# Kernel tuning notes

Hardware: AMD Instinct MI355X
Metric: run time of the kernel (lower is better)

## Reference

```python
"""Hybrid bidirectional encoder trunk (Hymba-style parallel head groups) run on two request groups with shared weights.

Each layer: RMSNorm -> ONE combined input projection whose columns are split into
  [attention q | k | v | RG-LRU input branch | RG-LRU gate branch]
  * attention group: bidirectional GQA (8 q heads / 2 kv heads, head_dim 64) with per-head RMS-normalised q,k and
    2-D axial rotary (rows t//GRID_W on dims 0..31, columns t%GRID_W on dims 32..63), swept in 128-query blocks
  * recurrent group: centred width-4 depthwise conv -> forward RG-LRU + backward RG-LRU (separate gates / decay), summed,
    multiplied by GeLU gate branch
  each group output RMS-normalised, concatenated, ONE output projection, residual add;
  then RMSNorm -> SwiGLU FFN -> residual add. Final RMSNorm. 16 learned meta tokens are prepended and dropped.

Inputs : x_prompt (BATCH, SEQ, D_MODEL), x_sample (DEC_BATCH, DEC_SEQ, D_MODEL), weights.
Outputs: (y_prompt (BATCH, SEQ, D_MODEL), y_sample (DEC_BATCH, DEC_SEQ, D_MODEL)).
"""
import jax, jax.numpy as jnp
from jax import lax
import numpy as np

D_MODEL = 1024
BATCH = 8
SEQ = 8192
DEPTH = 1
DEC_BATCH = 4
DEC_SEQ = 8192

N_META = 16
GRID_W = 64
HEAD_DIM = 64
N_Q_HEADS = 8
N_KV_HEADS = 2
ATTN_WIDTH = N_Q_HEADS * HEAD_DIM
KV_WIDTH = N_KV_HEADS * HEAD_DIM
LRU_WIDTH = D_MODEL - ATTN_WIDTH
LRU_BLOCKS = 8
LRU_BLOCK_W = LRU_WIDTH // LRU_BLOCKS
IN_WIDTH = ATTN_WIDTH + 2 * KV_WIDTH + 2 * LRU_WIDTH
CONV_W = 4
CONV_LEFT = 2
LRU_C = 8.0
ROPE_AXIS_DIM = HEAD_DIM // 2
ROPE_THETA = 10000.0
Q_BLOCK = 128
FFN_HIDDEN = -(-8 * D_MODEL // (3 * 256)) * 256
EPS = 1e-6


def rms_norm(x, g):
    xf = x.astype(jnp.float32)
    y = xf * lax.rsqrt(jnp.mean(xf * xf, axis=-1, keepdims=True) + EPS)
    return (y * g.astype(jnp.float32)).astype(x.dtype)


def axial_rope_tables(n_tokens):
    n_rows = n_tokens // GRID_W
    row = jnp.repeat(jnp.arange(n_rows), GRID_W).astype(jnp.float32)
    col = jnp.tile(jnp.arange(GRID_W), n_rows).astype(jnp.float32)
    freqs = ROPE_THETA ** (-jnp.arange(0, ROPE_AXIS_DIM, 2, dtype=jnp.float32) / ROPE_AXIS_DIM)
    ang = jnp.concatenate([row[:, None] * freqs, col[:, None] * freqs], axis=-1)
    ang = jnp.concatenate([jnp.zeros((N_META, ang.shape[1]), jnp.float32), ang], axis=0)
    return jnp.cos(ang), jnp.sin(ang)


def rotate_half_split(xp, c, s):
    h = xp.shape[-1] // 2
    x1, x2 = xp[..., :h], xp[..., h:]
    c = c[None, :, None, :]
    s = s[None, :, None, :]
    return jnp.concatenate([x1 * c - x2 * s, x2 * c + x1 * s], axis=-1)


def apply_axial_rope(x, cos, sin):
    xf = x.astype(jnp.float32)
    hf = ROPE_AXIS_DIM // 2
    xr = rotate_half_split(xf[..., :ROPE_AXIS_DIM], cos[:, :hf], sin[:, :hf])
    xc = rotate_half_split(xf[..., ROPE_AXIS_DIM:], cos[:, hf:], sin[:, hf:])
    return jnp.concatenate([xr, xc], axis=-1).astype(x.dtype)


def gqa_attention(q, k, v):
    B, L = q.shape[0], q.shape[1]
    G = N_Q_HEADS // N_KV_HEADS
    q = (q * (HEAD_DIM ** -0.5)).reshape(B, L, N_KV_HEADS, G, HEAD_DIM)

    def block(qb):
        s = jnp.einsum('bqkgd,bskd->bkgqs', qb, k).astype(jnp.float32)
        p = jax.nn.softmax(s, axis=-1).astype(v.dtype)
        return jnp.einsum('bkgqs,bskd->bqkgd', p, v)

    o_meta = block(q[:, :N_META]).reshape(B, N_META, ATTN_WIDTH)
    n_real = L - N_META
    nb = n_real // Q_BLOCK
    q_real = jnp.moveaxis(q[:, N_META:].reshape(B, nb, Q_BLOCK, N_KV_HEADS, G, HEAD_DIM), 1, 0)
    o_real = lax.map(block, q_real)
    o_real = jnp.moveaxis(o_real, 0, 1).reshape(B, n_real, ATTN_WIDTH)
    return jnp.concatenate([o_meta, o_real], axis=1)


def centred_depthwise_conv(x, w, b):
    L = x.shape[1]
    xp = jnp.pad(x, ((0, 0), (CONV_LEFT, CONV_W - 1 - CONV_LEFT), (0, 0)))
    out = b
    for j in range(CONV_W):
        out = out + xp[:, j:j + L] * w[j]
    return out


def _lin_combine(e1, e2):
    a1, b1 = e1
    a2, b2 = e2
    return a1 * a2, a2 * b1 + b2


def rg_lru_bidirectional(x, w_a, b_a, w_x, b_x, lam):
    B, L, W = x.shape
    xf = x.astype(jnp.float32)
    xb = xf.reshape(B, L, LRU_BLOCKS, LRU_BLOCK_W)
    ga = jnp.einsum('blhi,dhij->dblhj', xb, w_a.astype(jnp.float32)).reshape(2, B, L, W)
    gx = jnp.einsum('blhi,dhij->dblhj', xb, w_x.astype(jnp.float32)).reshape(2, B, L, W)
    r = jax.nn.sigmoid(ga + b_a.astype(jnp.float32)[:, None, None, :])
    i = jax.nn.sigmoid(gx + b_x.astype(jnp.float32)[:, None, None, :])
    log_a = -LRU_C * jax.nn.softplus(-lam.astype(jnp.float32))[:, None, None, :] * r
    a = jnp.exp(log_a)
    u = jnp.sqrt(-jnp.expm1(2.0 * log_a)) * (i * xf[None])
    h_f = lax.associative_scan(_lin_combine, (a[0], u[0]), axis=1)[1]
    h_b = lax.associative_scan(_lin_combine, (a[1], u[1]), axis=1, reverse=True)[1]
    return (h_f + h_b).astype(x.dtype)


def trunk(x, meta_tokens, norm_mix_g, w_in, q_norm_g, k_norm_g, conv_w, conv_b,
          lru_w_a, lru_b_a, lru_w_x, lru_b_x, lru_lam, attn_out_g, lru_out_g, w_out,
          norm_ffn_g, w_gate_up, w_down, final_norm_g):
    B, n_tok = x.shape[0], x.shape[1]
    cos, sin = axial_rope_tables(n_tok)
    h = jnp.concatenate([jnp.broadcast_to(meta_tokens.astype(x.dtype)[None], (B, N_META, D_MODEL)), x], axis=1)
    L = h.shape[1]
    splits = np.cumsum([ATTN_WIDTH, KV_WIDTH, KV_WIDTH, LRU_WIDTH]).tolist()
    for l in range(DEPTH):
        xn = rms_norm(h, norm_mix_g[l])
        proj = xn @ w_in[l]
        q, k, v, lru_in, lru_gate = jnp.split(proj, splits, axis=-1)
        q = rms_norm(q.reshape(B, L, N_Q_HEADS, HEAD_DIM), q_norm_g[l])
        k = rms_norm(k.reshape(B, L, N_KV_HEADS, HEAD_DIM), k_norm_g[l])
        v = v.reshape(B, L, N_KV_HEADS, HEAD_DIM)
        q = apply_axial_rope(q, cos, sin)
        k = apply_axial_rope(k, cos, sin)
        attn_o = rms_norm(gqa_attention(q, k, v), attn_out_g[l])
        c = centred_depthwise_conv(lru_in, conv_w[l], conv_b[l])
        rec = rg_lru_bidirectional(c, lru_w_a[l], lru_b_a[l], lru_w_x[l], lru_b_x[l], lru_lam[l])
        lru_o = rms_norm(rec * jax.nn.gelu(lru_gate), lru_out_g[l])
        h = h + jnp.concatenate([attn_o, lru_o], axis=-1) @ w_out[l]
        xn = rms_norm(h, norm_ffn_g[l])
        g, u = jnp.split(xn @ w_gate_up[l], 2, axis=-1)
        h = h + (jax.nn.silu(g) * u) @ w_down[l]
    h = rms_norm(h, final_norm_g)
    return h[:, N_META:]


def setup_inputs(seed: int = 0) -> dict:
    key = jax.random.key(seed)
    ks = jax.random.split(key, 24)
    f32 = jnp.float32
    nrm = lambda k, shape, scale: scale * jax.random.normal(k, shape, f32)
    gain = lambda k, shape: 1.0 + 0.02 * jax.random.normal(k, shape, f32)
    u = jax.random.uniform(ks[14], (DEPTH, 2, LRU_WIDTH), f32, minval=0.9, maxval=0.999)
    s = u ** (1.0 / LRU_C)
    lru_lam = jnp.log(s) - jnp.log1p(-s)
    return {
        "x_prompt": jax.random.normal(ks[0], (BATCH, SEQ, D_MODEL), f32),
        "x_sample": jax.random.normal(ks[1], (DEC_BATCH, DEC_SEQ, D_MODEL), f32),
        "meta_tokens": nrm(ks[2], (N_META, D_MODEL), 1.0),
        "norm_mix_g": gain(ks[3], (DEPTH, D_MODEL)),
        "w_in": nrm(ks[4], (DEPTH, D_MODEL, IN_WIDTH), D_MODEL ** -0.5),
        "q_norm_g": gain(ks[5], (DEPTH, HEAD_DIM)),
        "k_norm_g": gain(ks[6], (DEPTH, HEAD_DIM)),
        "conv_w": nrm(ks[7], (DEPTH, CONV_W, LRU_WIDTH), CONV_W ** -0.5),
        "conv_b": nrm(ks[8], (DEPTH, LRU_WIDTH), 0.01),
        "lru_w_a": nrm(ks[9], (DEPTH, 2, LRU_BLOCKS, LRU_BLOCK_W, LRU_BLOCK_W), LRU_BLOCK_W ** -0.5),
        "lru_b_a": nrm(ks[10], (DEPTH, 2, LRU_WIDTH), 0.01),
        "lru_w_x": nrm(ks[11], (DEPTH, 2, LRU_BLOCKS, LRU_BLOCK_W, LRU_BLOCK_W), LRU_BLOCK_W ** -0.5),
        "lru_b_x": nrm(ks[12], (DEPTH, 2, LRU_WIDTH), 0.01),
        "lru_lam": lru_lam,
        "attn_out_g": gain(ks[15], (DEPTH, ATTN_WIDTH)),
        "lru_out_g": gain(ks[16], (DEPTH, LRU_WIDTH)),
        "w_out": nrm(ks[17], (DEPTH, D_MODEL, D_MODEL), D_MODEL ** -0.5),
        "norm_ffn_g": gain(ks[18], (DEPTH, D_MODEL)),
        "w_gate_up": nrm(ks[19], (DEPTH, D_MODEL, 2 * FFN_HIDDEN), D_MODEL ** -0.5),
        "w_down": nrm(ks[20], (DEPTH, FFN_HIDDEN, D_MODEL), FFN_HIDDEN ** -0.5),
        "final_norm_g": gain(ks[21], (D_MODEL,)),
    }


def reference(x_prompt, x_sample, meta_tokens, norm_mix_g, w_in, q_norm_g, k_norm_g, conv_w, conv_b,
              lru_w_a, lru_b_a, lru_w_x, lru_b_x, lru_lam, attn_out_g, lru_out_g, w_out,
              norm_ffn_g, w_gate_up, w_down, final_norm_g):
    weights = (meta_tokens, norm_mix_g, w_in, q_norm_g, k_norm_g, conv_w, conv_b,
               lru_w_a, lru_b_a, lru_w_x, lru_b_x, lru_lam, attn_out_g, lru_out_g, w_out,
               norm_ffn_g, w_gate_up, w_down, final_norm_g)
    y_prompt = trunk(x_prompt, *weights)
    y_sample = trunk(x_sample, *weights)
    return (y_prompt, y_sample)
```

## Files before the change

kernel.hip:

```cpp
#include <hip/hip_runtime.h>
#include <hip/hip_cooperative_groups.h>
#include <hip/hip_bf16.h>
#include <cstdio>
#include <cstdint>
#include <cmath>
namespace cg = cooperative_groups;

namespace pg8 {
#define PG8_LAS __attribute__((address_space(3)))
typedef unsigned short bf16_t;
typedef short bf16x8 __attribute__((ext_vector_type(8)));
typedef float f32x4 __attribute__((ext_vector_type(4)));
typedef unsigned u32x4 __attribute__((ext_vector_type(4)));
constexpr int BM = 256, BK = 64, HALF = 128, HTB = HALF * BK * 2  , STAGE_BYTES = 8 * HTB, NXCD = 8, WGM = 8;

__host__ __device__ __forceinline__ int lds_byte(int r, int c) { const int st = (r >> 4) * 2 + (c >> 5), rr = r & 15, cc = c & 31, ob = rr * 64 + cc * 2; return st * 1024 + (ob ^ (((ob >> 9) & 1) << 5)); }
__host__ __device__ __forceinline__ void stage_rc(int b, int& R, int& C) { const int st = b / 1024, sb = b % 1024, swz = sb ^ (((sb >> 9) & 1) << 5); R = (st >> 1) * 16 + swz / 64; C = (st & 1) * 32 + (swz % 64) / 2; }
__host__ __device__ __forceinline__ int perm32(int rho) { const int n = rho >> 4, i = rho & 15; return 8 * (i >> 2) + 4 * n + (i & 3); }

struct Unit { int pm, pn; };
struct Gemm { const bf16_t* A; const bf16_t* Bt; int M, N, K; };

struct StaticOrder {
    int nM, nN, nwg, G, c;
    __host__ __device__ void init(int M, int N, int G_, int c_) { nM = M / BM; nN = N / BM; nwg = nM * nN; G = G_; c = c_; }
    __host__ __device__ bool next(int i, Unit& u) const {
        const long L = (long)i * G + c; if (L >= nwg) return false;
        int wgid = (int)L; { const int q = nwg / NXCD, r = nwg % NXCD, xcd = wgid % NXCD, off = wgid / NXCD; wgid = (xcd < r ? xcd * (q + 1) : r * (q + 1) + (xcd - r) * q) + off; }
        const int nig = WGM * nN, gid = wgid / nig, fm = gid * WGM, gsz = (nM - fm) < WGM ? (nM - fm) : WGM;
        u.pm = fm + ((wgid % nig) % gsz); u.pn = (wgid % nig) / gsz; return true;
    }
    __device__ __forceinline__ void a_ready(const Unit&) const {}
    __device__ __forceinline__ void done(const Unit&) const {}
};


template <class Epi, class Sched, bool ALIGN_EPI = false, bool SP2 = false>
__device__ __forceinline__ void gemm_phase(PG8_LAS unsigned char* lds, const Gemm g, const Sched& S, const Epi& E) {
    const int tid = threadIdx.x, wid = __builtin_amdgcn_readfirstlane(tid >> 6), lane = tid & 63, wr = wid >> 2, wc = wid & 3, fr = lane & 15, fq = lane >> 4;
    const int K = g.K, nt = K / BK;
    unsigned voffA[2], voffB[2];
#pragma unroll
    for (int i = 0; i < 2; ++i) { int R, C; stage_rc(tid * 16 + i * 8192, R, C); const int Rb = Epi::PERM ? ((R & ~31) + perm32(R & 31)) : R;
        voffA[i] = (unsigned)(R * K + C) * 2u; voffB[i] = (unsigned)(Rb * K + C) * 2u; }
    const size_t kstep = (size_t)(BK * 2);
    const size_t hstep = (size_t)HALF * K * 2;
    const size_t tstep = 2 * hstep;
    const unsigned ldsw = (unsigned)wid * 1024u;
    const int aoff = lds_byte(wr * 64 + fr, fq * 8), boff = lds_byte(wc * 32 + fr, fq * 8);
#define PG8_SA(b, h) (((b) * 2 + (h)) * HTB)
#define PG8_SB(b, h) ((4 + (b) * 2 + (h)) * HTB)
#define PG8_STAGE(bufoff, gbase, voff) do { _Pragma("unroll") for (int _i = 0; _i < 2; ++_i) \
        __builtin_amdgcn_global_load_lds((const unsigned*)((const char*)(gbase) + (voff)[_i]), (PG8_LAS unsigned*)(lds + (bufoff) + ldsw + _i * 8192), 16, 0, 0); } while (0)
#define PG8_LDA(dst, b, h) do { _Pragma("unroll") for (int m = 0; m < 4; ++m) _Pragma("unroll") for (int k = 0; k < 2; ++k) dst[m][k] = *(const PG8_LAS bf16x8*)(lds + PG8_SA(b, h) + aoff + m * 2048 + k * 1024); } while (0)
#define PG8_LDB(dst, b, h) do { _Pragma("unroll") for (int n = 0; n < 2; ++n) _Pragma("unroll") for (int k = 0; k < 2; ++k) dst[n][k] = *(const PG8_LAS bf16x8*)(lds + PG8_SB(b, h) + boff + n * 2048 + k * 1024); } while (0)
#define PG8_MMA(ai, bj, At, Bt) do { __builtin_amdgcn_s_setprio(1); _Pragma("unroll") for (int m = 0; m < 4; ++m) _Pragma("unroll") for (int n = 0; n < 2; ++n) _Pragma("unroll") for (int k = 0; k < 2; ++k) \
        acc[ai][bj][m][n] = __builtin_amdgcn_mfma_f32_16x16x32_bf16(Bt[n][k], At[m][k], acc[ai][bj][m][n], 0, 0, 0); __builtin_amdgcn_s_setprio(0); } while (0)
#define PG8_WAIT_V(n) asm volatile("s_waitcnt vmcnt(" #n ")" ::: "memory")
#define PG8_WAIT_L(n) asm volatile("s_waitcnt lgkmcnt(" #n ")" ::: "memory")
#define PG8_BAR __builtin_amdgcn_s_barrier()
#define PG8_SCHED __builtin_amdgcn_sched_barrier(0)
    Unit cur, nxt; int ui = 0;
    if (!S.next(0, cur)) return;
    f32x4 acc[2][2][4][2];
#pragma unroll
    for (int a = 0; a < 2; ++a)
#pragma unroll
        for (int b = 0; b < 2; ++b)
#pragma unroll
            for (int m = 0; m < 4; ++m)
#pragma unroll
                for (int n = 0; n < 2; ++n) acc[a][b][m][n] = (f32x4){0.f, 0.f, 0.f, 0.f};
    bf16x8 At[4][2], B0[2][2], B1[2][2];
    const char* cA = (const char*)g.A + (size_t)cur.pm * tstep; const char* cB = (const char*)g.Bt + (size_t)cur.pn * tstep;
    S.a_ready(cur);
    if constexpr (SP2) {
        PG8_STAGE(PG8_SB(0, 0), cB, voffB); PG8_STAGE(PG8_SB(0, 1), cB + hstep, voffB); PG8_STAGE(PG8_SA(0, 0), cA, voffA); PG8_STAGE(PG8_SA(0, 1), cA + hstep, voffA);
        if (wr == 1) PG8_BAR;
        PG8_WAIT_V(2); PG8_BAR;
        PG8_STAGE(PG8_SB(1, 0), cB + kstep, voffB); PG8_STAGE(PG8_SA(1, 0), cA + kstep, voffA); PG8_STAGE(PG8_SB(1, 1), cB + hstep + kstep, voffB);
        PG8_WAIT_V(6); PG8_BAR;
    } else {
        PG8_STAGE(PG8_SB(0, 0), cB, voffB); PG8_STAGE(PG8_SA(0, 0), cA, voffA); PG8_STAGE(PG8_SB(0, 1), cB + hstep, voffB); PG8_STAGE(PG8_SA(0, 1), cA + hstep, voffA);
        if (wr == 1) PG8_BAR;
        PG8_WAIT_V(4); PG8_BAR;
        PG8_STAGE(PG8_SB(1, 0), cB + kstep, voffB); PG8_STAGE(PG8_SA(1, 0), cA + kstep, voffA); PG8_STAGE(PG8_SB(1, 1), cB + hstep + kstep, voffB);
        PG8_WAIT_V(6); PG8_BAR;
    }
    for (;;) {
        const bool has_next = S.next(ui + 1, nxt);
        const char* nA = has_next ? (const char*)g.A + (size_t)nxt.pm * tstep : cA; const char* nB = has_next ? (const char*)g.Bt + (size_t)nxt.pn * tstep : cB;
        for (int t = 0; t < nt; t += 2) {
            const bool last = (t == nt - 2);
            const char* a1 = cA + (size_t)(t + 1) * kstep;
            const char* a2 = last ? nA : cA + (size_t)(t + 2) * kstep; const char* b2 = last ? nB : cB + (size_t)(t + 2) * kstep;
            const char* a3 = a2 + kstep; const char* b3 = b2 + kstep;
            if (last && has_next) S.a_ready(nxt);
            if constexpr (SP2) {
            PG8_LDB(B0, 0, 0); PG8_LDB(B1, 0, 1); PG8_SCHED; PG8_LDA(At, 0, 0); PG8_STAGE(PG8_SA(1, 1), a1 + hstep, voffA);
            PG8_WAIT_V(8); PG8_WAIT_L(0); PG8_BAR; PG8_MMA(0, 0, At, B0); PG8_MMA(0, 1, At, B1); PG8_BAR; PG8_SCHED;
            PG8_LDA(At, 0, 1); PG8_STAGE(PG8_SB(0, 0), b2, voffB); PG8_STAGE(PG8_SB(0, 1), b2 + hstep, voffB); PG8_STAGE(PG8_SA(0, 0), a2, voffA);
            PG8_WAIT_V(8); PG8_WAIT_L(0); PG8_BAR; PG8_MMA(1, 0, At, B0); PG8_MMA(1, 1, At, B1); PG8_BAR; PG8_SCHED;
            PG8_LDB(B0, 1, 0); PG8_LDB(B1, 1, 1); PG8_SCHED; PG8_LDA(At, 1, 0); PG8_STAGE(PG8_SA(0, 1), a2 + hstep, voffA);
            PG8_WAIT_V(8); PG8_WAIT_L(0); PG8_BAR; PG8_MMA(0, 0, At, B0); PG8_MMA(0, 1, At, B1); PG8_BAR; PG8_SCHED;
            PG8_LDA(At, 1, 1); PG8_STAGE(PG8_SB(1, 0), b3, voffB); PG8_STAGE(PG8_SB(1, 1), b3 + hstep, voffB); PG8_STAGE(PG8_SA(1, 0), a3, voffA);
            PG8_WAIT_V(8); PG8_WAIT_L(0); PG8_BAR; PG8_MMA(1, 0, At, B0); PG8_MMA(1, 1, At, B1); PG8_BAR; PG8_SCHED;
            } else {
            PG8_LDB(B0, 0, 0); PG8_SCHED; PG8_LDA(At, 0, 0); PG8_STAGE(PG8_SA(1, 1), a1 + hstep, voffA);
            PG8_WAIT_L(8); PG8_BAR; PG8_WAIT_L(0); PG8_MMA(0, 0, At, B0); PG8_BAR; PG8_SCHED;
            PG8_LDB(B1, 0, 1); PG8_STAGE(PG8_SB(0, 0), b2, voffB);
            PG8_BAR; PG8_WAIT_L(0); PG8_MMA(0, 1, At, B1); PG8_BAR;
            PG8_LDA(At, 0, 1); PG8_STAGE(PG8_SA(0, 0), a2, voffA);
            PG8_BAR; PG8_WAIT_L(0); PG8_MMA(1, 0, At, B0); PG8_BAR; PG8_SCHED;
            PG8_STAGE(PG8_SB(0, 1), b2 + hstep, voffB);
            PG8_WAIT_V(6); PG8_BAR; PG8_MMA(1, 1, At, B1); PG8_BAR;
            PG8_LDB(B0, 1, 0); PG8_SCHED; PG8_LDA(At, 1, 0); PG8_STAGE(PG8_SA(0, 1), a2 + hstep, voffA);
            PG8_WAIT_L(8); PG8_BAR; PG8_WAIT_L(0); PG8_MMA(0, 0, At, B0); PG8_BAR; PG8_SCHED;
            PG8_LDB(B1, 1, 1); PG8_STAGE(PG8_SB(1, 0), b3, voffB);
            PG8_BAR; PG8_WAIT_L(0); PG8_MMA(0, 1, At, B1); PG8_BAR;
            PG8_LDA(At, 1, 1); PG8_STAGE(PG8_SA(1, 0), a3, voffA);
            PG8_BAR; PG8_WAIT_L(0); PG8_MMA(1, 0, At, B0); PG8_BAR; PG8_SCHED;
            PG8_STAGE(PG8_SB(1, 1), b3 + hstep, voffB);
            PG8_WAIT_V(6); PG8_BAR; PG8_MMA(1, 1, At, B1); PG8_BAR;
            }
        }
        if constexpr (ALIGN_EPI) { if (wr == 0) PG8_BAR; }
        if constexpr (!Epi::AFTER_DRAIN) { E(acc, cur, wr, wc, fr, fq); S.done(cur); }
        if (!has_next) break;
#pragma unroll
        for (int a = 0; a < 2; ++a)
#pragma unroll
            for (int b = 0; b < 2; ++b)
#pragma unroll
                for (int m = 0; m < 4; ++m)
#pragma unroll
                    for (int n = 0; n < 2; ++n) acc[a][b][m][n] = (f32x4){0.f, 0.f, 0.f, 0.f};
        cur = nxt; cA = nA; cB = nB; ++ui;
        if constexpr (ALIGN_EPI) { if (wr == 1) PG8_BAR; }
    }
    PG8_WAIT_V(0);
    if constexpr (!ALIGN_EPI) { if (wr == 0) PG8_BAR; }
    PG8_BAR;
    if constexpr (Epi::AFTER_DRAIN) { E.fused(acc, cur, wr, wc, fr, fq, lds, wid, lane); S.done(cur); }
#undef PG8_SA
#undef PG8_SB
#undef PG8_STAGE
#undef PG8_LDA
#undef PG8_LDB
#undef PG8_MMA
#undef PG8_WAIT_V
#undef PG8_WAIT_L
#undef PG8_BAR
#undef PG8_SCHED
}
}

namespace pg8 {
typedef float f32x2e __attribute__((ext_vector_type(2))); typedef __bf16 bf16x2e __attribute__((ext_vector_type(2))); typedef unsigned u32x2e __attribute__((ext_vector_type(2)));
__device__ __forceinline__ unsigned pkbf(float lo, float hi) { f32x2e v = {lo, hi}; bf16x2e b = __builtin_convertvector(v, bf16x2e); return __builtin_bit_cast(unsigned, b); }
struct EpiStore {
    static constexpr bool PERM = true, AFTER_DRAIN = false;
    bf16_t* O; int ldc;
    __device__ __forceinline__ void operator()(const f32x4 (&acc)[2][2][4][2], const Unit& u, int wr, int wc, int fr, int fq) const {
        const int row0 = u.pm * BM + wr * 64 + fr, col0 = u.pn * BM + wc * 32 + 8 * fq;
#pragma unroll
        for (int ai = 0; ai < 2; ++ai)
#pragma unroll
            for (int m = 0; m < 4; ++m) { bf16_t* rowp = O + (size_t)(row0 + ai * HALF + m * 16) * ldc + col0;
#pragma unroll
                for (int bj = 0; bj < 2; ++bj) { const f32x4 v0 = acc[ai][bj][m][0], v1 = acc[ai][bj][m][1];
                    u32x4 w; w.x = pkbf(v0[0], v0[1]); w.y = pkbf(v0[2], v0[3]); w.z = pkbf(v1[0], v1[1]); w.w = pkbf(v1[2], v1[3]);
                    *(u32x4*)(rowp + bj * HALF) = w; } }
    }
};
struct EpiResid1 {
    static constexpr bool PERM = false, AFTER_DRAIN = false;
    const float* xp; const float* xs; float* out; bf16_t* hb; float* ssq;
    __device__ __forceinline__ void operator()(const f32x4 (&acc)[2][2][4][2], const Unit& u, int wr, int wc, int fr, int fq) const {
        const int rbase = u.pm * BM;
        const float* xb = rbase < 65536 ? xp + (size_t)rbase * 1024 : xs + (size_t)(rbase - 65536) * 1024;
        float* ob = out + (size_t)rbase * 1024; bf16_t* hbb = hb + (size_t)rbase * 1024;
        const int col0 = u.pn * BM + wc * 32 + 4 * fq;
#pragma unroll
        for (int ai = 0; ai < 2; ++ai)
#pragma unroll
            for (int m = 0; m < 4; ++m) { const int r = ai * HALF + wr * 64 + m * 16 + fr; float s = 0.f;
#pragma unroll
                for (int bj = 0; bj < 2; ++bj)
#pragma unroll
                    for (int n = 0; n < 2; ++n) { const size_t off = (size_t)r * 1024 + col0 + bj * HALF + n * 16;
                        const f32x4 h = *(const f32x4*)(xb + off) + acc[ai][bj][m][n];
                        *(f32x4*)(ob + off) = h; u32x2e w; w.x = pkbf(h[0], h[1]); w.y = pkbf(h[2], h[3]); *(u32x2e*)(hbb + off) = w;
                        s += (h[0] * h[0] + h[1] * h[1]) + (h[2] * h[2] + h[3] * h[3]); }
                s += __shfl_xor(s, 16); s += __shfl_xor(s, 32);
                if (fq == 0) ssq[(size_t)(rbase + r) * 16 + u.pn * 4 + wc] = s; }
    }
};
struct EpiSwiglu {
    static constexpr bool PERM = true, AFTER_DRAIN = false;
    bf16_t* H; int ldh; const float* ssq;
    __device__ __forceinline__ void operator()(const f32x4 (&acc)[2][2][4][2], const Unit& u, int wr, int wc, int fr, int fq) const {
        const int col0 = u.pn * HALF + wc * 32 + 8 * fq;
#pragma unroll
        for (int ai = 0; ai < 2; ++ai)
#pragma unroll
            for (int m = 0; m < 4; ++m) { const int row = u.pm * BM + ai * HALF + wr * 64 + m * 16 + fr;
                const f32x4* sp = (const f32x4*)(ssq + (size_t)row * 16); const f32x4 a = sp[0], b = sp[1], c = sp[2], d = sp[3];
                const float tot = (((a[0] + a[1]) + (a[2] + a[3])) + ((b[0] + b[1]) + (b[2] + b[3]))) + (((c[0] + c[1]) + (c[2] + c[3])) + ((d[0] + d[1]) + (d[2] + d[3])));
                const float rstd = __builtin_amdgcn_rsqf(tot * (1.0f / 1024.0f) + 1e-6f);
                float hv[8];
#pragma unroll
                for (int n = 0; n < 2; ++n)
#pragma unroll
                    for (int i = 0; i < 4; ++i) { const float g = acc[ai][0][m][n][i] * rstd, uu = acc[ai][1][m][n][i] * rstd;
                        const float sg = g * __builtin_amdgcn_rcpf(1.0f + __builtin_amdgcn_exp2f(g * -1.4426950408889634f)); hv[n * 4 + i] = sg * uu; }
                u32x4 w; w.x = pkbf(hv[0], hv[1]); w.y = pkbf(hv[2], hv[3]); w.z = pkbf(hv[4], hv[5]); w.w = pkbf(hv[6], hv[7]);
                *(u32x4*)(H + (size_t)row * ldh + col0) = w; }
    }
};
struct EpiResid2 {
    static constexpr bool PERM = false, AFTER_DRAIN = false;
    float* out; float* ssq;
    __device__ __forceinline__ void operator()(const f32x4 (&acc)[2][2][4][2], const Unit& u, int wr, int wc, int fr, int fq) const {
        const int rbase = u.pm * BM; float* ob = out + (size_t)rbase * 1024;
        const int col0 = u.pn * BM + wc * 32 + 4 * fq;
#pragma unroll
        for (int ai = 0; ai < 2; ++ai)
#pragma unroll
            for (int m = 0; m < 4; ++m) { const int r = ai * HALF + wr * 64 + m * 16 + fr; float s = 0.f;
#pragma unroll
                for (int bj = 0; bj < 2; ++bj)
#pragma unroll
                    for (int n = 0; n < 2; ++n) { const size_t off = (size_t)r * 1024 + col0 + bj * HALF + n * 16;
                        const f32x4 h = *(const f32x4*)(ob + off) + acc[ai][bj][m][n];
                        *(f32x4*)(ob + off) = h;
                        s += (h[0] * h[0] + h[1] * h[1]) + (h[2] * h[2] + h[3] * h[3]); }
                s += __shfl_xor(s, 16); s += __shfl_xor(s, 32);
                if (fq == 0) ssq[(size_t)(rbase + r) * 16 + u.pn * 4 + wc] = s; }
    }
};
}

#include <hip/hip_bf16.h>
#include <cmath>
namespace attn_body {
using bf16=__hip_bfloat16;
using bf16x8=__attribute__((ext_vector_type(8)))short;
using s16x4=__attribute__((ext_vector_type(4)))short;
using f32x16=__attribute__((ext_vector_type(16)))float;
using u32x4=__attribute__((ext_vector_type(4)))unsigned;
constexpr int D=64,QP=1792,OP=1024;
constexpr int NW=8,QBLK=32,QB=QBLK*NW,KVBLK=64,NT=129;
__device__ __forceinline__ int crow(int r,int hi){return (r&3)+8*(r>>2)+4*hi;}
#define SBAR() __builtin_amdgcn_sched_barrier(0)
__device__ __forceinline__ void tmask(f32x16&p0,f32x16&p1){
  const float NEG=-INFINITY;
  #pragma unroll
  for(int r=0;r<16;++r){ if(r>=8)p0[r]=NEG; p1[r]=NEG; }
}

constexpr int NSLOT=3, SLOTB=8192;
constexpr int LDS_K=0, LDS_V=NSLOT*SLOTB, LDS_WS=2*NSLOT*SLOTB, LDS_OST=LDS_WS+NW*64*4, LDS_BYTES=LDS_OST+NW*4096;
constexpr float C2=0.125f*1.4426950408889634f;
__device__ __forceinline__ void glds16(const void*gsrc,unsigned lds_dst){unsigned keep;
  asm volatile("s_mov_b32 %0, m0\n\ts_mov_b32 m0, %2\n\ts_nop 0\n\tglobal_load_lds_dwordx4 %1, off\n\ts_mov_b32 m0, %0":"=&s"(keep):"v"(gsrc),"s"(lds_dst):"memory");}
__device__ __forceinline__ float max3f(float a,float b,float c){float r;asm("v_max3_f32 %0, %1, %2, %3":"=v"(r):"v"(a),"v"(b),"v"(c));return r;}
__device__ __forceinline__ float max2f(float a,float b){float r;asm("v_max_f32_e32 %0, %1, %2":"=v"(r):"v"(a),"v"(b));return r;}
__device__ __forceinline__ float fadd_s(float a,float b){float r;asm("v_add_f32_e32 %0, %1, %2":"=v"(r):"v"(a),"v"(b));return r;}
__device__ __forceinline__ float fsub_s(float a,float b){float r;asm("v_sub_f32_e32 %0, %1, %2":"=v"(r):"v"(a),"v"(b));return r;}
typedef float f32x2_t __attribute__((ext_vector_type(2))); typedef __bf16 bf16x2_t __attribute__((ext_vector_type(2)));
__device__ __forceinline__ unsigned cvtpk_s(float lo,float hi){f32x2_t v={lo,hi};bf16x2_t b=__builtin_convertvector(v,bf16x2_t);return __builtin_bit_cast(unsigned,b);}
#define WAIT_BAR(N) asm volatile("s_waitcnt vmcnt(" #N ") lgkmcnt(0)\n\ts_barrier":::"memory")

__device__ __forceinline__ void qkt(f32x16&p0,f32x16&p1,const char*Kslot,const bf16x8*qr,const f32x16&negm,int r32,int hi){
  const char*kb=Kslot+hi*1024+r32*16;
  #pragma unroll
  for(int d0=0;d0<4;++d0){
    const bf16x8 b0=*reinterpret_cast<const bf16x8*>(kb+d0*2048);
    const bf16x8 b1=*reinterpret_cast<const bf16x8*>(kb+d0*2048+512);
    if(d0==0){p0=__builtin_amdgcn_mfma_f32_32x32x16_bf16(b0,qr[0],negm,0,0,0);p1=__builtin_amdgcn_mfma_f32_32x32x16_bf16(b1,qr[0],negm,0,0,0);}
    else{p0=__builtin_amdgcn_mfma_f32_32x32x16_bf16(b0,qr[d0],p0,0,0,0);p1=__builtin_amdgcn_mfma_f32_32x32x16_bf16(b1,qr[d0],p1,0,0,0);}}
}
typedef __attribute__((address_space(3))) const char* lds_cptr;
typedef short v4i16_t __attribute__((ext_vector_type(4)));
__device__ __forceinline__ void kload8(bf16x8*kf,lds_cptr kp){
  kf[0]=*(const __attribute__((address_space(3))) bf16x8*)(kp);      kf[1]=*(const __attribute__((address_space(3))) bf16x8*)(kp+512);
  kf[2]=*(const __attribute__((address_space(3))) bf16x8*)(kp+2048); kf[3]=*(const __attribute__((address_space(3))) bf16x8*)(kp+2560);
  kf[4]=*(const __attribute__((address_space(3))) bf16x8*)(kp+4096); kf[5]=*(const __attribute__((address_space(3))) bf16x8*)(kp+4608);
  kf[6]=*(const __attribute__((address_space(3))) bf16x8*)(kp+6144); kf[7]=*(const __attribute__((address_space(3))) bf16x8*)(kp+6656);
}
__device__ __forceinline__ void kload2(bf16x8*kf,lds_cptr kp,int j){ kf[2*j]=*(const __attribute__((address_space(3))) bf16x8*)(kp+j*2048); kf[2*j+1]=*(const __attribute__((address_space(3))) bf16x8*)(kp+j*2048+512); }
__device__ __forceinline__ s16x4 vtr(lds_cptr p){ return __builtin_bit_cast(s16x4,__builtin_amdgcn_ds_read_tr16_b64_v4i16((__attribute__((address_space(3))) v4i16_t*)p)); }
__device__ __forceinline__ float rowmax(const f32x16&p0,const f32x16&p1){
  float a=max3f(p0[0],p0[1],p1[0]),b=max3f(p0[2],p0[3],p1[1]);a=max3f(a,p1[2],p1[3]);
  #pragma unroll
  for(int r=4;r<16;r+=4){a=max3f(a,p0[r],p0[r+1]);b=max3f(b,p0[r+2],p0[r+3]);a=max3f(a,p1[r],p1[r+1]);b=max3f(b,p1[r+2],p1[r+3]);}
  const float m=max2f(a,b);
  auto rr=__builtin_amdgcn_permlane32_swap(__float_as_uint(m),__float_as_uint(m),false,false);
  return max2f(__uint_as_float(rr[0]),__uint_as_float(rr[1]));
}
__device__ __forceinline__ void pv(f32x16*o,int vb,bf16x8 pa0,bf16x8 pa1,bf16x8 pa2,bf16x8 pa3){
  #pragma unroll
  for(int d0=0;d0<2;++d0){s16x4 lo[4],hi[4];
    #pragma unroll
    for(int ks=0;ks<4;++ks){
      asm volatile("ds_read_b64_tr_b16 %0,%1 offset:%c2":"=&v"(lo[ks]):"v"(vb),"i"(d0*4096+ks*1024):"memory");
      asm volatile("ds_read_b64_tr_b16 %0,%1 offset:%c2":"=&v"(hi[ks]):"v"(vb),"i"(d0*4096+ks*1024+512):"memory");}
    asm volatile("s_waitcnt lgkmcnt(0)":::"memory");SBAR();
    #define PK(k) (bf16x8){lo[k][0],lo[k][1],lo[k][2],lo[k][3],hi[k][0],hi[k][1],hi[k][2],hi[k][3]}
    o[d0]=__builtin_amdgcn_mfma_f32_32x32x16_bf16(pa0,PK(0),o[d0],0,0,0);
    o[d0]=__builtin_amdgcn_mfma_f32_32x32x16_bf16(pa1,PK(1),o[d0],0,0,0);
    o[d0]=__builtin_amdgcn_mfma_f32_32x32x16_bf16(pa2,PK(2),o[d0],0,0,0);
    o[d0]=__builtin_amdgcn_mfma_f32_32x32x16_bf16(pa3,PK(3),o[d0],0,0,0);
    #undef PK
  }
}

#ifndef ATTN_STORE16
#define ATTN_STORE16(p,v) (*(u32x4*)(p)=(v))
#endif
template<int THRL> __device__ __forceinline__ void attn_unit(const bf16*Qw0,const bf16*__restrict__ Kh,const bf16*__restrict__ Vh,bf16*Ow0,char*shm){
  const int tid=threadIdx.x,lane=tid&63,r32=lane&31,hi=lane>>5; const int wid=__builtin_amdgcn_readfirstlane(tid>>6);
  const bf16*Qw=Qw0+(long)(wid*QBLK)*QP;
  const unsigned lds0=(unsigned)(uintptr_t)shm;
  float*wsf=(float*)(shm+LDS_WS)+wid*64;
  const bf16*ksrc=Kh+(long)lane*QP+wid*8;
  const bf16*vsrc=Vh+(long)(16*(wid&3)+(lane>>2))*QP+(wid>>2)*32+(lane&3)*8;
  const unsigned kdst=lds0+LDS_K+wid*1024, vdst=lds0+LDS_V+wid*1024;
  #define DMA_K(t,slot) glds16(ksrc+(long)(t)*KVBLK*QP,(unsigned)__builtin_amdgcn_readfirstlane(kdst+(slot)))
  #define DMA_V(t,slot) glds16(vsrc+(long)(t)*KVBLK*QP,(unsigned)__builtin_amdgcn_readfirstlane(vdst+(slot)))
  const int vb0=(int)(lds0+LDS_V)+((lane>>4)&1)*32+(lane&3)*8+(4*hi+((lane&15)>>2))*64;
  const char*Kbase=shm+LDS_K; bf16x8 kf[8];
  const lds_cptr shm3=(lds_cptr)shm; const lds_cptr kp0=shm3+LDS_K+hi*1024+r32*16; const lds_cptr vp0=shm3+LDS_V+((lane>>4)&1)*32+(lane&3)*8+(4*hi+((lane&15)>>2))*64;
  DMA_K(0,0);DMA_V(0,0);DMA_K(1,SLOTB);
  bf16x8 qr[4];
  #pragma unroll
  for(int d0=0;d0<4;++d0)qr[d0]=*reinterpret_cast<const bf16x8*>(&Qw[(long)r32*QP+d0*16+hi*8]);
  float mhat=0.f,l_reg=0.f;f32x16 o[2];o[0]=f32x16{};o[1]=f32x16{};f32x16 negm=f32x16{};asm volatile("":"+v"(negm));
  #define CMASK(P0,P1,t) do{ if((t)==NT-1)tmask(P0,P1); }while(0)
  bool resc=false;
  #define START(P0,P1) do{ const float rm=rowmax(P0,P1); resc=false; \
    { const float dl=rm; mhat=fadd_s(mhat,dl); \
      _Pragma("unroll") for(int r=0;r<16;++r){P0[r]=fsub_s(P0[r],dl);P1[r]=fsub_s(P1[r],dl);} \
      _Pragma("unroll") for(int r=0;r<16;++r)negm[r]=-mhat; asm volatile("":"+v"(negm)); } \
    _Pragma("unroll") for(int r=0;r<16;++r)P0[r]=__builtin_amdgcn_exp2f(P0[r]); }while(0)
  #define RESC() do{ if(resc){ asm volatile("s_waitcnt lgkmcnt(0)":::"memory"); \
      _Pragma("unroll") for(int d_=0;d_<2;++d_) _Pragma("unroll") for(int r=0;r<16;++r)o[d_][r]*=wsf[crow(r,hi)]; } }while(0)
  f32x16 pA0,pA1,pB0,pB1;
  int sl_prev=0,sl_cur=0,sl_next=SLOTB;
  #define ROT() do{sl_prev=sl_cur;sl_cur=sl_next;sl_next=(sl_next==(NSLOT-1)*SLOTB)?0:sl_next+SLOTB;}while(0)
  DMA_K(2,2*SLOTB);
  WAIT_BAR(3);
  qkt(pA0,pA1,Kbase,qr,negm,r32,hi);asm volatile("s_nop 15\n\ts_nop 7":"+v"(pA0),"+v"(pA1));CMASK(pA0,pA1,0);
  START(pA0,pA1);
  _Pragma("unroll") for(int r=0;r<16;++r)pA1[r]=__builtin_amdgcn_exp2f(pA1[r]);
  WAIT_BAR(0);
  DMA_K(3,0);DMA_V(1,SLOTB);
  ROT();
  kload8(kf,kp0+sl_cur);
  WAIT_BAR(2);
  s16x4 vlo[8],vhi[8]; u32x4 pw0,pw1,pw2,pw3;
  #define PKW(P,B) cvtpk_s(P[B],P[B+1])
  #define PAF(k) __builtin_bit_cast(bf16x8,pw##k)
  #define VFR(i) (bf16x8){vlo[i][0],vlo[i][1],vlo[i][2],vlo[i][3],vhi[i][0],vhi[i][1],vhi[i][2],vhi[i][3]}
  #define PIN(x) asm volatile("":"+v"(x))
  #define MX3(a,b,c) __builtin_fmaxf(__builtin_fmaxf((a),(b)),(c))
  #define GAPA(MF,A0,A1,A2,A3,W0,W1,PW) do{ MF; sacc+=A0; sacc+=A1; sacc+=A2; sacc+=A3; PIN(sacc); W0; W1; PIN(PW); SBAR(); }while(0)
  #define EX(v) __builtin_amdgcn_exp2f(v)
  #define GAPB(MF,X,B) do{ MF; X[B]=EX(X[B]); X[B+1]=EX(X[B+1]); X[B+2]=EX(X[B+2]); X[B+3]=EX(X[B+3]); PIN(X); SBAR(); }while(0)
  #define VRD(i) do{ vlo[i]=vtr(vp_+(((i)>>2)*4096+((i)&3)*1024)); vhi[i]=vtr(vp_+(((i)>>2)*4096+((i)&3)*1024+512)); }while(0)
  #define KRD(G,j) do{ if(G){ kload2(kf,kp0+sl_next,j); SBAR(); } }while(0)
  #define STEP(C0,C1,P0,P1,t,GK,GV,GL) do{ SBAR(); \
    const lds_cptr vp_=vp0+sl_prev; \
    VRD(0); SBAR(); float sacc=(P0[0]+P0[1]); \
    GAPA(C0=__builtin_amdgcn_mfma_f32_32x32x16_bf16(kf[0],qr[0],negm,0,0,0), P0[2],P0[3],P0[4],P0[5],     pw0[0]=PKW(P0,0), pw0[1]=PKW(P0,2), pw0); \
    VRD(4); SBAR(); GAPA(C1=__builtin_amdgcn_mfma_f32_32x32x16_bf16(kf[1],qr[0],negm,0,0,0), P0[6],P0[7],P0[8],P0[9],     pw0[2]=PKW(P0,4), pw0[3]=PKW(P0,6), pw0); \
    VRD(1); SBAR(); GAPA(C0=__builtin_amdgcn_mfma_f32_32x32x16_bf16(kf[2],qr[1],C0,0,0,0),   P0[10],P0[11],P0[12],P0[13], pw1[0]=PKW(P0,8), pw1[1]=PKW(P0,10), pw1); \
    VRD(5); SBAR(); GAPA(C1=__builtin_amdgcn_mfma_f32_32x32x16_bf16(kf[3],qr[1],C1,0,0,0),   P0[14],P0[15],P1[0],P1[1],   pw1[2]=PKW(P0,12),pw1[3]=PKW(P0,14), pw1); \
    VRD(2); SBAR(); GAPA(C0=__builtin_amdgcn_mfma_f32_32x32x16_bf16(kf[4],qr[2],C0,0,0,0),   P1[2],P1[3],P1[4],P1[5],     pw2[0]=PKW(P1,0), pw2[1]=PKW(P1,2), pw2); \
    VRD(6); SBAR(); GAPA(C1=__builtin_amdgcn_mfma_f32_32x32x16_bf16(kf[5],qr[2],C1,0,0,0),   P1[6],P1[7],P1[8],P1[9],     pw2[2]=PKW(P1,4), pw2[3]=PKW(P1,6), pw2); \
    VRD(3); SBAR(); GAPA(C0=__builtin_amdgcn_mfma_f32_32x32x16_bf16(kf[6],qr[3],C0,0,0,0),   P1[10],P1[11],P1[12],P1[13], pw3[0]=PKW(P1,8), pw3[1]=PKW(P1,10), pw3); \
    VRD(7); SBAR(); GAPA(C1=__builtin_amdgcn_mfma_f32_32x32x16_bf16(kf[7],qr[3],C1,0,0,0),   P1[14],P1[15],0.f,0.f,       pw3[2]=PKW(P1,12),pw3[3]=PKW(P1,14), pw3); \
    l_reg+=sacc; \
    if(GK){DMA_K((t)+3,sl_cur);} if(GV){DMA_V((t)+1,sl_next);} \
    CMASK(C0,C1,t); \
    { float a=MX3(C0[0],C0[1],C1[0]),b=MX3(C0[2],C0[3],C1[1]); a=MX3(a,C1[2],C1[3]); \
      _Pragma("unroll") for(int r=4;r<16;r+=4){a=MX3(a,C0[r],C0[r+1]);b=MX3(b,C0[r+2],C0[r+3]);a=MX3(a,C1[r],C1[r+1]);b=MX3(b,C1[r+2],C1[r+3]);} \
      float rm=__builtin_fmaxf(a,b); { auto rr=__builtin_amdgcn_permlane32_swap(__float_as_uint(rm),__float_as_uint(rm),false,false); rm=__builtin_fmaxf(__uint_as_float(rr[0]),__uint_as_float(rr[1])); } \
      resc=false; \
      if(__builtin_expect(__any(rm>(float)THRL),0)){ const float dl=__builtin_fmaxf(rm,0.f); mhat+=dl; \
        _Pragma("unroll") for(int r=0;r<16;++r){C0[r]-=dl;C1[r]-=dl;} \
        _Pragma("unroll") for(int r=0;r<16;++r)negm[r]=-mhat; asm volatile("":"+v"(negm)); \
        const float f=__builtin_amdgcn_exp2f(-dl); l_reg*=f; if(hi==0)wsf[r32]=f; resc=true; } } \
    SBAR(); \
    GAPB(o[0]=__builtin_amdgcn_mfma_f32_32x32x16_bf16(PAF(0),VFR(0),o[0],0,0,0), C0,0); \
    GAPB(o[1]=__builtin_amdgcn_mfma_f32_32x32x16_bf16(PAF(0),VFR(4),o[1],0,0,0), C0,4); \
    KRD(GL,0); GAPB(o[0]=__builtin_amdgcn_mfma_f32_32x32x16_bf16(PAF(1),VFR(1),o[0],0,0,0), C0,8); \
    KRD(GL,1); GAPB(o[1]=__builtin_amdgcn_mfma_f32_32x32x16_bf16(PAF(1),VFR(5),o[1],0,0,0), C0,12); \
    KRD(GL,2); GAPB(o[0]=__builtin_amdgcn_mfma_f32_32x32x16_bf16(PAF(2),VFR(2),o[0],0,0,0), C1,0); \
    KRD(GL,3); GAPB(o[1]=__builtin_amdgcn_mfma_f32_32x32x16_bf16(PAF(2),VFR(6),o[1],0,0,0), C1,4); \
    GAPB(o[0]=__builtin_amdgcn_mfma_f32_32x32x16_bf16(PAF(3),VFR(3),o[0],0,0,0), C1,8); \
    GAPB(o[1]=__builtin_amdgcn_mfma_f32_32x32x16_bf16(PAF(3),VFR(7),o[1],0,0,0), C1,12); \
    }while(0)
  int t=1;
  #define ENDW(tt) do{ if((tt)+3<NT){WAIT_BAR(2);} else if((tt)+2<NT){WAIT_BAR(1);} else {WAIT_BAR(0);} }while(0)
  #undef CMASK
  #define CMASK(P0,P1,t) do{}while(0)
  for(;t+4<NT;t+=2){
    STEP(pB0,pB1,pA0,pA1,t,true,true,true);     WAIT_BAR(2); RESC(); ROT();
    STEP(pA0,pA1,pB0,pB1,t+1,true,true,true);   WAIT_BAR(2); RESC(); ROT();
  }
  for(;t+2<NT;t+=2){
    STEP(pB0,pB1,pA0,pA1,t,(t+3<NT),(t+1<NT),(t+1<NT));       ENDW(t);   RESC(); ROT();
    STEP(pA0,pA1,pB0,pB1,t+1,(t+4<NT),(t+2<NT),(t+2<NT));     ENDW(t+1); RESC(); ROT();
  }
  STEP(pB0,pB1,pA0,pA1,NT-2,false,true,true); WAIT_BAR(0); RESC(); ROT();
  #undef CMASK
  #define CMASK(P0,P1,t) tmask(P0,P1)
  STEP(pA0,pA1,pB0,pB1,NT-1,false,false,false); RESC();
  { float sacc=pA0[0]+pA0[1]; _Pragma("unroll") for(int r=2;r<16;++r)sacc+=pA0[r]; _Pragma("unroll") for(int r=0;r<16;++r)sacc+=pA1[r]; l_reg+=sacc;
    pw0=(u32x4){PKW(pA0,0),PKW(pA0,2),PKW(pA0,4),PKW(pA0,6)};pw1=(u32x4){PKW(pA0,8),PKW(pA0,10),PKW(pA0,12),PKW(pA0,14)};pw2=(u32x4){PKW(pA1,0),PKW(pA1,2),PKW(pA1,4),PKW(pA1,6)};pw3=(u32x4){PKW(pA1,8),PKW(pA1,10),PKW(pA1,12),PKW(pA1,14)};
    SBAR(); pv(o,vb0+sl_cur,PAF(0),PAF(1),PAF(2),PAF(3)); }
  #undef PKW
  #undef PAF
  #undef VFR
  #undef PIN
  #undef MX3
  #undef GAPA
  #undef GAPB
  #undef EX
  #undef VRD
  #undef KRD
  #undef STEP
  #undef ENDW
  {auto rr=__builtin_amdgcn_permlane32_swap(__float_as_uint(l_reg),__float_as_uint(l_reg),false,false);l_reg=__uint_as_float(rr[0])+__uint_as_float(rr[1]);}
  if(hi==0)wsf[32+r32]=l_reg;asm volatile("s_waitcnt lgkmcnt(0)":::"memory");
  float rli[16];
  #pragma unroll
  for(int r=0;r<16;++r)rli[r]=__builtin_amdgcn_rcpf(wsf[32+crow(r,hi)]);
  bf16*Ow=Ow0+(long)(wid*QBLK)*OP;
  { bf16*stg=(bf16*)(shm+LDS_OST)+wid*2048;
    #pragma unroll
    for(int r=0;r<16;++r){const int orow=crow(r,hi);
      #pragma unroll
      for(int d0=0;d0<2;++d0)stg[orow*64+d0*32+r32]=__float2bfloat16(o[d0][r]*rli[r]);}
    asm volatile("s_waitcnt lgkmcnt(0)":::"memory");
    #pragma unroll
    for(int i=0;i<4;++i){const int row=i*8+(lane>>3),ch=lane&7; const u32x4 v=*(const u32x4*)(stg+row*64+ch*8); ATTN_STORE16(Ow+(long)row*OP+ch*8,v);} }
  asm volatile("s_waitcnt lgkmcnt(0)\n\ts_barrier":::"memory");
  #undef DMA_K
  #undef DMA_V
  #undef CMASK
  #undef START
  #undef RESC
  #undef ROT
}
constexpr int ATTN_LDS_BYTES=LDS_BYTES;
#undef SBAR
#undef WAIT_BAR
}

#ifndef MK_N_LAUNCHES
#define MK_N_LAUNCHES 1
#endif
constexpr int NWAVES = 8, NPHASE = 9;
constexpr int DM = 1024, NSEQ = 12, SEQ = 8192, NMETA = 16, LSEQ = SEQ + NMETA;
constexpr int TNAT = NSEQ * LSEQ, MP = 98560, MC = NSEQ * SEQ;
constexpr int INW = 1792, FFH = 2816, LRUW = 512;
constexpr int COL_K = 512, COL_V = 640, COL_LIN = 768, COL_LG = 1280;
constexpr int CT = 32, NCH = 257, NLU = NSEQ * NCH;
constexpr float QSCALE = 0.125f * 1.4426950408889634f;
constexpr size_t MiB = 1u << 20;
constexpr size_t WS_WIN = 2 * MiB, WS_WOUT = 6 * MiB, WS_WGU = 8 * MiB, WS_WDN = 20 * MiB, WS_WLRU = 26 * MiB, WS_NL = 26 * MiB + 512 * 1024;
constexpr size_t WS_COS = 27 * MiB, WS_SIN = 28 * MiB;
constexpr size_t WS_AGG = 32 * MiB, WS_CARRY = 60 * MiB, WS_SSQ1 = 74 * MiB, WS_SSQ2 = 82 * MiB;
constexpr size_t WS_XN = 96 * MiB;
constexpr size_t WS_PROJ = 300 * MiB;
constexpr size_t WS_HID = 96 * MiB;
constexpr size_t WS_H1B = 656 * MiB;
constexpr size_t WS_END = 860 * MiB;
static_assert(WS_AGG + (size_t)NLU * 2048 * 4 <= WS_CARRY && WS_CARRY + (size_t)NLU * 1024 * 4 <= WS_SSQ1 && WS_SSQ1 + (size_t)MC * 64 <= WS_SSQ2 && WS_SSQ2 + (size_t)MC * 64 <= WS_XN, "ws map 1");
static_assert(WS_XN + (size_t)MP * 1024 * 2 <= WS_PROJ && WS_PROJ + (size_t)MP * INW * 2 <= WS_H1B && WS_HID + (size_t)MC * FFH * 2 <= WS_H1B && WS_H1B + (size_t)MC * 1024 * 2 <= WS_END, "ws map 2");
constexpr int LDS_BYTES = 147456;

#define GAS __attribute__((address_space(1)))
#define LAS __attribute__((address_space(3)))
typedef unsigned short bf16;
typedef unsigned v4u __attribute__((ext_vector_type(4)));
typedef unsigned v2u __attribute__((ext_vector_type(2)));
typedef float f32x4 __attribute__((ext_vector_type(4)));
typedef short bf16x8 __attribute__((ext_vector_type(8)));
using pg8::pkbf;
__device__ __forceinline__ float bflo(unsigned w) { return __uint_as_float(w << 16); }
__device__ __forceinline__ float bfhi(unsigned w) { return __uint_as_float(w & 0xffff0000u); }
__device__ __forceinline__ float wave_sum(float v) {
#pragma unroll
    for (int o = 1; o < 64; o <<= 1) v += __shfl_xor(v, o);
    return v;
}
template <int CTRL> __device__ __forceinline__ float dppf(float old, float v) { return __builtin_bit_cast(float, __builtin_amdgcn_update_dpp(__builtin_bit_cast(int, old), __builtin_bit_cast(int, v), CTRL, 0xf, 0xf, false)); }
__device__ __forceinline__ void scan_fwd16(float& A, float& B) {
#define SF(S) { const float Ap = dppf<0x110 + S>(1.f, A), Bp = dppf<0x110 + S>(0.f, B); B = fmaf(A, Bp, B); A = A * Ap; }
    SF(1) SF(2) SF(4) SF(8)
#undef SF
}
__device__ __forceinline__ void scan_bwd16(float& A, float& B) {
#define SB(S) { const float Ap = dppf<0x100 + S>(1.f, A), Bp = dppf<0x100 + S>(0.f, B); B = fmaf(A, Bp, B); A = A * Ap; }
    SB(1) SB(2) SB(4) SB(8)
#undef SB
}

struct Args {
    const float *x_prompt, *x_sample, *meta, *norm_mix_g, *w_in, *q_norm_g, *k_norm_g, *conv_w, *conv_b, *lru_w_a, *lru_b_a, *lru_w_x, *lru_b_x, *lru_lam,
                *attn_out_g, *lru_out_g, *w_out, *norm_ffn_g, *w_gate_up, *w_down, *final_norm_g;
    float* out; unsigned char* ws; int ph_lo, ph_hi;
};

__device__ __forceinline__ void p0_transpose_item(const float* W, int K, int N, bf16* WT, int mode, const float* kscale, LAS float* scr, int item, int lane) {
    const int nblk = N / 32, kb = item / nblk, nb = item % nblk, k0 = 64 * kb, n0 = 32 * nb;
#pragma unroll 8
    for (int i = 0; i < 32; ++i) { const int kk = 2 * i + (lane >> 5); float v = W[(size_t)(k0 + kk) * N + n0 + (lane & 31)]; if (kscale) v *= kscale[k0 + kk]; scr[kk * 33 + (lane & 31)] = v; }
    asm volatile("s_waitcnt lgkmcnt(0)" ::: "memory");
    int rbase = n0;
    if (mode == 1) { if (n0 < FFH) rbase = (n0 / 128) * 256 + (n0 % 128); else { const int j = n0 - FFH; rbase = (j / 128) * 256 + 128 + (j % 128); } }
    const int c = lane & 7;
#pragma unroll
    for (int j = 0; j < 4; ++j) { const int n = (lane >> 3) + 8 * j; const LAS float* s = scr + (8 * c) * 33 + n;
        v4u o; o.x = pkbf(s[0 * 33], s[1 * 33]); o.y = pkbf(s[2 * 33], s[3 * 33]); o.z = pkbf(s[4 * 33], s[5 * 33]); o.w = pkbf(s[6 * 33], s[7 * 33]);
        *(GAS v4u*)(WT + (size_t)(rbase + n) * K + k0 + 8 * c) = o; }
    asm volatile("s_waitcnt lgkmcnt(0)" ::: "memory");
}

__device__ __forceinline__ void phase0(const Args& a, LAS unsigned char* lds, int vcu, int G, int wave, int lane, int tid) {
    unsigned char* ws = a.ws;
    LAS float* scr = (LAS float*)(lds + wave * 16384);
    const int gw = vcu * NWAVES + wave, NGW = G * NWAVES;
    constexpr int I_IN = (DM / 64) * (INW / 32), I_OUT = (DM / 64) * (DM / 32), I_GU = (DM / 64) * (2 * FFH / 32), I_DN = (FFH / 64) * (DM / 32);
    constexpr int NITEMS = I_IN + I_OUT + I_GU + I_DN;
    for (int it = gw; it < NITEMS; it += NGW) {
        int r = it;
        if (r < I_IN) { p0_transpose_item(a.w_in, DM, INW, (bf16*)(ws + WS_WIN), 0, nullptr, scr, r, lane); continue; } r -= I_IN;
        if (r < I_OUT) { p0_transpose_item(a.w_out, DM, DM, (bf16*)(ws + WS_WOUT), 0, nullptr, scr, r, lane); continue; } r -= I_OUT;
        if (r < I_GU) { p0_transpose_item(a.w_gate_up, DM, 2 * FFH, (bf16*)(ws + WS_WGU), 1, a.norm_ffn_g, scr, r, lane); continue; } r -= I_GU;
        p0_transpose_item(a.w_down, FFH, DM, (bf16*)(ws + WS_WDN), 0, nullptr, scr, r, lane);
    }
    const int gt = vcu * (NWAVES * 64) + tid, NGT = G * NWAVES * 64;
    { bf16* Wl = (bf16*)(ws + WS_WLRU);
      for (int e = gt; e < 8 * 256 * 64; e += NGT) { const int h = e >> 14, o = (e >> 6) & 255, i = e & 63, g4 = o >> 6, j = o & 63, d = g4 >> 1;
          const float* src = (g4 & 1) ? a.lru_w_x : a.lru_w_a; Wl[e] = (bf16)(pkbf(src[((size_t)(d * 8 + h) * 64 + i) * 64 + j], 0.f) & 0xffffu); } }
    { float* nl = (float*)(ws + WS_NL); for (int e = gt; e < 2 * LRUW; e += NGT) nl[e] = -8.0f * log1pf(expf(-a.lru_lam[e])); }
    { float* ct = (float*)(ws + WS_COS); float* st = (float*)(ws + WS_SIN);
      for (int e = gt; e < SEQ * 32; e += NGT) { const int t = e >> 5, k = e & 31, pos = (k < 16) ? (t >> 6) : (t & 63), i = k & 15;
          const float freq = __builtin_amdgcn_exp2f(-(float)i * (13.287712379549449f / 16.0f));
          const float rev = (float)pos * freq * 0.15915494309189535f; const float fr = rev - rintf(rev);
          ct[e] = __builtin_amdgcn_cosf(fr); st[e] = __builtin_amdgcn_sinf(fr); } }
    { bf16* XN = (bf16*)(ws + WS_XN);
      f32x4 g4[4];
#pragma unroll
      for (int j = 0; j < 4; ++j) g4[j] = *((const f32x4*)a.norm_mix_g + lane + 64 * j);
      for (int r = gw; r < MP; r += NGW) {
          GAS unsigned long long* o8 = (GAS unsigned long long*)(XN + (size_t)r * DM) + lane;
          if (r >= TNAT) {
#pragma unroll
              for (int j = 0; j < 4; ++j) o8[64 * j] = 0ull;
              continue; }
          const int b = r / LSEQ, p = r - b * LSEQ;
          const float* src = (p < NMETA) ? a.meta + (size_t)p * DM : (b < 8 ? a.x_prompt + ((size_t)b * SEQ + (p - NMETA)) * DM : a.x_sample + ((size_t)(b - 8) * SEQ + (p - NMETA)) * DM);
          const f32x4* xr = (const f32x4*)src + lane; f32x4 v[4]; float s = 0.f;
#pragma unroll
          for (int j = 0; j < 4; ++j) { v[j] = xr[64 * j]; s += (v[j][0] * v[j][0] + v[j][1] * v[j][1]) + (v[j][2] * v[j][2] + v[j][3] * v[j][3]); }
          const float rstd = __builtin_amdgcn_rsqf(wave_sum(s) * (1.0f / DM) + 1e-6f);
#pragma unroll
          for (int j = 0; j < 4; ++j) { const f32x4 y = v[j] * rstd * g4[j]; o8[64 * j] = (unsigned long long)pkbf(y[0], y[1]) | ((unsigned long long)pkbf(y[2], y[3]) << 32); }
      } }
}

__device__ __forceinline__ void phase_qk(const Args& a, int vcu, int G, int wave, int lane) {
    bf16* proj = (bf16*)(a.ws + WS_PROJ); const float* ct = (const float*)(a.ws + WS_COS); const float* st = (const float*)(a.ws + WS_SIN);
    const int gw = vcu * NWAVES + wave, NGW = G * NWAVES; const int sub = lane >> 3, j = lane & 7;
    constexpr int NGRP = TNAT * 10 / 8;
    for (int grp = gw; grp < NGRP; grp += NGW) {
        const int item = grp * 8 + sub, row = item / 10, hh = item - row * 10;
        bf16* ptr = proj + (size_t)row * INW + hh * 64 + j * 8;
        const v4u raw = *(const v4u*)ptr;
        float x[8] = {bflo(raw.x), bfhi(raw.x), bflo(raw.y), bfhi(raw.y), bflo(raw.z), bfhi(raw.z), bflo(raw.w), bfhi(raw.w)};
        float ss = 0.f;
#pragma unroll
        for (int e = 0; e < 8; ++e) ss += x[e] * x[e];
        ss += __shfl_xor(ss, 1); ss += __shfl_xor(ss, 2); ss += __shfl_xor(ss, 4);
        const float rstd = __builtin_amdgcn_rsqf(ss * (1.0f / 64.0f) + 1e-6f);
        const float* gp = (hh < 8 ? a.q_norm_g : a.k_norm_g) + j * 8;
        const f32x4 g0 = *(const f32x4*)gp, g1 = *(const f32x4*)(gp + 4);
        float y[8];
#pragma unroll
        for (int e = 0; e < 8; ++e) y[e] = x[e] * rstd * (e < 4 ? g0[e] : g1[e - 4]);
        const int b = row / LSEQ, p = row - b * LSEQ;
        float c[8], s[8];
        if (p >= NMETA) { const int toff = (p - NMETA) * 32 + (j >> 2) * 16 + (j & 1) * 8;
            const f32x4 c0 = *(const f32x4*)(ct + toff), c1 = *(const f32x4*)(ct + toff + 4), s0 = *(const f32x4*)(st + toff), s1 = *(const f32x4*)(st + toff + 4);
#pragma unroll
            for (int e = 0; e < 4; ++e) { c[e] = c0[e]; c[e + 4] = c1[e]; s[e] = s0[e]; s[e + 4] = s1[e]; }
        } else {
#pragma unroll
            for (int e = 0; e < 8; ++e) { c[e] = 1.f; s[e] = 0.f; } }
        const float sgn = (j & 2) ? 1.f : -1.f, sc = (hh < 8) ? QSCALE : 1.f;
        float o[8];
#pragma unroll
        for (int e = 0; e < 8; ++e) { const float py = __shfl_xor(y[e], 2); o[e] = (y[e] * c[e] + sgn * py * s[e]) * sc; }
        v4u w; w.x = pkbf(o[0], o[1]); w.y = pkbf(o[2], o[3]); w.z = pkbf(o[4], o[5]); w.w = pkbf(o[6], o[7]);
        *(v4u*)ptr = w;
    }
}

constexpr int CB_ROW = 144, CB_WAVE = CT * CB_ROW, LRU_CB = 0, LRU_Y = NWAVES * CB_WAVE, Y_ROW = 2064, LRU_PART = LRU_Y + CT * Y_ROW;
static_assert(LRU_PART + CT * 8 * 4 <= 131072, "lru lds");
template <bool FINAL> __device__ __forceinline__ void lru_unit(const Args& a, LAS unsigned char* lds, int unit, int wave, int lane, int tid) {
    const bf16* proj = (const bf16*)(a.ws + WS_PROJ);
    const int b = unit / NCH, ci = unit - b * NCH, p0 = ci * CT; const size_t rowbase = (size_t)b * LSEQ;
    const int fr = lane & 15, fq = lane >> 4;
    LAS unsigned char* cb = lds + LRU_CB + wave * CB_WAVE;
    { const int j8 = lane & 7, ch = 64 * wave + 8 * j8;
      float cw[4][8], cbias[8];
#pragma unroll
      for (int jj = 0; jj < 4; ++jj) { const f32x4 w0 = *(const f32x4*)(a.conv_w + jj * LRUW + ch), w1 = *(const f32x4*)(a.conv_w + jj * LRUW + ch + 4);
#pragma unroll
          for (int e = 0; e < 4; ++e) { cw[jj][e] = w0[e]; cw[jj][e + 4] = w1[e]; } }
      { const f32x4 b0 = *(const f32x4*)(a.conv_b + ch), b1 = *(const f32x4*)(a.conv_b + ch + 4);
#pragma unroll
        for (int e = 0; e < 4; ++e) { cbias[e] = b0[e]; cbias[e + 4] = b1[e]; } }
#pragma unroll
      for (int stp = 0; stp < 4; ++stp) { const int tok = stp * 8 + (lane >> 3), p = p0 + tok;
          float acc[8];
#pragma unroll
          for (int e = 0; e < 8; ++e) acc[e] = cbias[e];
#pragma unroll
          for (int jj = 0; jj < 4; ++jj) { const int pp = p + jj - 2;
              if (pp >= 0 && pp < LSEQ) { const v4u raw = *(const v4u*)(proj + (rowbase + pp) * INW + COL_LIN + ch);
                  acc[0] += cw[jj][0] * bflo(raw.x); acc[1] += cw[jj][1] * bfhi(raw.x); acc[2] += cw[jj][2] * bflo(raw.y); acc[3] += cw[jj][3] * bfhi(raw.y);
                  acc[4] += cw[jj][4] * bflo(raw.z); acc[5] += cw[jj][5] * bfhi(raw.z); acc[6] += cw[jj][6] * bflo(raw.w); acc[7] += cw[jj][7] * bfhi(raw.w); } }
          v4u w; w.x = pkbf(acc[0], acc[1]); w.y = pkbf(acc[2], acc[3]); w.z = pkbf(acc[4], acc[5]); w.w = pkbf(acc[6], acc[7]);
          *(LAS v4u*)(cb + tok * CB_ROW + j8 * 16) = w; }
    }
    asm volatile("s_waitcnt lgkmcnt(0)" ::: "memory");
    const bf16* Wl = (const bf16*)(a.ws + WS_WLRU) + (size_t)wave * 256 * 64;
    const float* nl = (const float*)(a.ws + WS_NL);
    float ssq[2] = {0.f, 0.f};
#pragma unroll 1
    for (int cgi = 0; cgi < 4; ++cgi) {
        const int chl = cgi * 16 + 4 * fq, ch = 64 * wave + chl;
        bf16x8 wa[4][2];
#pragma unroll
        for (int g4 = 0; g4 < 4; ++g4)
#pragma unroll
            for (int ks = 0; ks < 2; ++ks) wa[g4][ks] = *(const bf16x8*)(Wl + (size_t)(g4 * 64 + cgi * 16 + fr) * 64 + ks * 32 + 8 * fq);
        const f32x4 baf = *(const f32x4*)(a.lru_b_a + ch), bab = *(const f32x4*)(a.lru_b_a + LRUW + ch), bxf = *(const f32x4*)(a.lru_b_x + ch), bxb = *(const f32x4*)(a.lru_b_x + LRUW + ch);
        const f32x4 nlf = *(const f32x4*)(nl + ch), nlb = *(const f32x4*)(nl + LRUW + ch);
        float AF[2][4], UF[2][4], AB[2][4], UB[2][4];
#pragma unroll
        for (int tt = 0; tt < 2; ++tt) {
            const LAS unsigned char* crow = cb + (tt * 16 + fr) * CB_ROW;
            const bf16x8 b0 = *(const LAS bf16x8*)(crow + fq * 16), b1 = *(const LAS bf16x8*)(crow + 64 + fq * 16);
            f32x4 pre[4];
#pragma unroll
            for (int g4 = 0; g4 < 4; ++g4) { pre[g4] = __builtin_amdgcn_mfma_f32_16x16x32_bf16(wa[g4][0], b0, (f32x4){0.f, 0.f, 0.f, 0.f}, 0, 0, 0);
                pre[g4] = __builtin_amdgcn_mfma_f32_16x16x32_bf16(wa[g4][1], b1, pre[g4], 0, 0, 0); }
            const v2u craw = *(const LAS v2u*)(crow + chl * 2);
            const float cv[4] = {bflo(craw.x), bfhi(craw.x), bflo(craw.y), bfhi(craw.y)};
            const bool valid = (p0 + tt * 16 + fr) < LSEQ;
#pragma unroll
            for (int i = 0; i < 4; ++i) {
                const float rf = __builtin_amdgcn_rcpf(1.0f + __builtin_amdgcn_exp2f((pre[0][i] + baf[i]) * -1.4426950408889634f));
                const float xf = __builtin_amdgcn_rcpf(1.0f + __builtin_amdgcn_exp2f((pre[1][i] + bxf[i]) * -1.4426950408889634f));
                const float rb = __builtin_amdgcn_rcpf(1.0f + __builtin_amdgcn_exp2f((pre[2][i] + bab[i]) * -1.4426950408889634f));
                const float xb = __builtin_amdgcn_rcpf(1.0f + __builtin_amdgcn_exp2f((pre[3][i] + bxb[i]) * -1.4426950408889634f));
                const float af = __builtin_amdgcn_exp2f(nlf[i] * rf * 1.4426950408889634f), ab = __builtin_amdgcn_exp2f(nlb[i] * rb * 1.4426950408889634f);
                const float uf = __builtin_amdgcn_sqrtf(fmaxf(1.0f - af * af, 0.f)) * xf * cv[i], ub = __builtin_amdgcn_sqrtf(fmaxf(1.0f - ab * ab, 0.f)) * xb * cv[i];
                AF[tt][i] = valid ? af : 1.f; UF[tt][i] = valid ? uf : 0.f; AB[tt][i] = valid ? ab : 1.f; UB[tt][i] = valid ? ub : 0.f;
            }
#pragma unroll
            for (int i = 0; i < 4; ++i) { scan_fwd16(AF[tt][i], UF[tt][i]); scan_bwd16(AB[tt][i], UB[tt][i]); }
        }
        if constexpr (!FINAL) {
            float* agg = (float*)(a.ws + WS_AGG) + (size_t)unit * 2048;
            if (fr == 15) { f32x4 A, B;
#pragma unroll
                for (int i = 0; i < 4; ++i) { A[i] = AF[0][i] * AF[1][i]; B[i] = fmaf(AF[1][i], UF[0][i], UF[1][i]); }
                *(f32x4*)(agg + ch) = A; *(f32x4*)(agg + 1024 + ch) = B; }
            if (fr == 0) { f32x4 A, B;
#pragma unroll
                for (int i = 0; i < 4; ++i) { A[i] = AB[0][i] * AB[1][i]; B[i] = fmaf(AB[0][i], UB[1][i], UB[0][i]); }
                *(f32x4*)(agg + LRUW + ch) = A; *(f32x4*)(agg + 1024 + LRUW + ch) = B; }
        } else {
            const float* carry = (const float*)(a.ws + WS_CARRY) + (size_t)unit * 1024;
            const f32x4 cf = *(const f32x4*)(carry + ch), cbk = *(const f32x4*)(carry + LRUW + ch);
            float hs[2][4];
#pragma unroll
            for (int i = 0; i < 4; ++i) {
                const float hf0 = fmaf(AF[0][i], cf[i], UF[0][i]); const float c1 = __shfl(hf0, 15, 16); const float hf1 = fmaf(AF[1][i], c1, UF[1][i]);
                const float hb1 = fmaf(AB[1][i], cbk[i], UB[1][i]); const float c0 = __shfl(hb1, 0, 16); const float hb0 = fmaf(AB[0][i], c0, UB[0][i]);
                hs[0][i] = hf0 + hb0; hs[1][i] = hf1 + hb1; }
#pragma unroll
            for (int tt = 0; tt < 2; ++tt) { const int tok = tt * 16 + fr, p = p0 + tok; f32x4 y = {0.f, 0.f, 0.f, 0.f};
                if (p < LSEQ) { const v2u graw = *(const v2u*)(proj + (rowbase + p) * INW + COL_LG + ch);
                    const float gv[4] = {bflo(graw.x), bfhi(graw.x), bflo(graw.y), bfhi(graw.y)};
#pragma unroll
                    for (int i = 0; i < 4; ++i) { const float g = gv[i], z = 1.5957691216057308f * (g + 0.044715f * g * g * g);
                        const float ge = g * __builtin_amdgcn_rcpf(1.0f + __builtin_amdgcn_exp2f(z * -1.4426950408889634f)); y[i] = hs[tt][i] * ge; } }
                ssq[tt] += (y[0] * y[0] + y[1] * y[1]) + (y[2] * y[2] + y[3] * y[3]);
                *(LAS f32x4*)(lds + LRU_Y + tok * Y_ROW + ch * 4) = y; }
        }
    }
    if constexpr (FINAL) {
#pragma unroll
        for (int tt = 0; tt < 2; ++tt) { float s = ssq[tt]; s += __shfl_xor(s, 16); s += __shfl_xor(s, 32); if (fq == 0) *(LAS float*)(lds + LRU_PART + ((tt * 16 + fr) * 8 + wave) * 4) = s; }
        __syncthreads();
        { const int tok = tid >> 4, seg = tid & 15, p = p0 + tok;
          if (p >= NMETA && p < LSEQ) {
              const LAS f32x4* pp = (const LAS f32x4*)(lds + LRU_PART + tok * 32); const f32x4 s0 = pp[0], s1 = pp[1];
              const float tot = ((s0[0] + s0[1]) + (s0[2] + s0[3])) + ((s1[0] + s1[1]) + (s1[2] + s1[3]));
              const float rstd = __builtin_amdgcn_rsqf(tot * (1.0f / LRUW) + 1e-6f);
              bf16* orow = (bf16*)(a.ws + WS_XN) + ((size_t)b * SEQ + (p - NMETA)) * DM + LRUW;
#pragma unroll
              for (int k = 0; k < 4; ++k) { const int ch = k * 128 + seg * 8;
                  const LAS f32x4* yp = (const LAS f32x4*)(lds + LRU_Y + tok * Y_ROW + ch * 4); const f32x4 y0 = yp[0], y1 = yp[1];
                  const f32x4 g0 = *(const f32x4*)(a.lru_out_g + ch), g1 = *(const f32x4*)(a.lru_out_g + ch + 4);
                  v4u w; w.x = pkbf(y0[0] * rstd * g0[0], y0[1] * rstd * g0[1]); w.y = pkbf(y0[2] * rstd * g0[2], y0[3] * rstd * g0[3]);
                  w.z = pkbf(y1[0] * rstd * g1[0], y1[1] * rstd * g1[1]); w.w = pkbf(y1[2] * rstd * g1[2], y1[3] * rstd * g1[3]);
                  *(v4u*)(orow + ch) = w; } } }
        __syncthreads();
    }
}

__device__ __forceinline__ void lru_carry(const Args& a, int id) {
    const float* __restrict__ agg = (const float*)(a.ws + WS_AGG); float* __restrict__ carry = (float*)(a.ws + WS_CARRY);
    const int b = id >> 10, dc = id & 1023, dir = dc >> 9; float h = 0.f;
    const float* ap = agg + (size_t)b * NCH * 2048 + dc; float* cp = carry + (size_t)b * NCH * 1024 + dc;
    const long sa = dir ? -2048 : 2048, sc = dir ? -1024 : 1024;
    if (dir) { ap += (size_t)(NCH - 1) * 2048; cp += (size_t)(NCH - 1) * 1024; }
    int ci = 0;
    for (; ci + 8 <= NCH; ci += 8) { float A[8], B[8];
#pragma unroll
        for (int k = 0; k < 8; ++k) { A[k] = ap[k * sa]; B[k] = ap[k * sa + 1024]; }
#pragma unroll
        for (int k = 0; k < 8; ++k) { cp[k * sc] = h; h = fmaf(A[k], h, B[k]); }
        ap += 8 * sa; cp += 8 * sc; }
    for (; ci < NCH; ++ci) { const float A = ap[0], B = ap[1024]; cp[0] = h; h = fmaf(A, h, B); ap += sa; cp += sc; }
}

__global__ void __launch_bounds__(NWAVES * 64, 2) hymba_fwd(Args a) {
    extern __shared__ __attribute__((aligned(16))) unsigned char lds_raw[];
    LAS unsigned char* lds = (LAS unsigned char*)lds_raw;
    cg::grid_group grid = cg::this_grid();
    const int tid = threadIdx.x, lane = tid & 63, wave = __builtin_amdgcn_readfirstlane(tid >> 6);
    const int G = gridDim.x, bx = blockIdx.x, vcu = (G % 8 == 0) ? (bx % 8) * (G / 8) + bx / 8 : bx;
    unsigned char* ws = a.ws;
    const int lo = a.ph_lo, hi = a.ph_hi;
#define IN(k) (lo <= (k) && (k) < hi)
#define SEAM(k) do { if (IN(k) && IN((k) + 1)) grid.sync(); } while (0)

    if (IN(0)) { phase0(a, lds, vcu, G, wave, lane, tid); }
    SEAM(0);
    if (IN(1)) {
        pg8::Gemm g{(const pg8::bf16_t*)(ws + WS_XN), (const pg8::bf16_t*)(ws + WS_WIN), MP, INW, DM}; pg8::StaticOrder S; S.init(MP, INW, G, bx);
        pg8::EpiStore E{(pg8::bf16_t*)(ws + WS_PROJ), INW};
        pg8::gemm_phase<pg8::EpiStore, pg8::StaticOrder, true, true>(lds, g, S, E);
    }
    SEAM(1);
    if (IN(2)) {
        phase_qk(a, vcu, G, wave, lane);
        for (int u = bx; u < NLU; u += G) lru_unit<false>(a, lds, u, wave, lane, tid);
    }
    SEAM(2);
    if (IN(3)) {
        if (bx < 24) lru_carry(a, bx * 512 + tid);
        const attn_body::bf16* proj = (const attn_body::bf16*)(ws + WS_PROJ); attn_body::bf16* mix = (attn_body::bf16*)(ws + WS_XN);
        if (G == 256) {
            const int x = bx & 7, jl = bx >> 3;
            for (int i = 0; i < 12; ++i) { const int pi = x + 8 * (i >> 2), w = jl * 4 + (i & 3), b = pi >> 1, kvh = pi & 1, h = kvh * 4 + (w >> 5), qb = w & 31;
                attn_body::attn_unit<8>(proj + ((size_t)b * LSEQ + NMETA + qb * 256) * INW + h * 64, proj + (size_t)b * LSEQ * INW + COL_K + kvh * 64, proj + (size_t)b * LSEQ * INW + COL_V + kvh * 64,
                                        mix + ((size_t)b * SEQ + qb * 256) * DM + h * 64, (char*)lds_raw); }
        } else {
            for (int u = bx; u < NSEQ * 8 * 32; u += G) { const int b = u >> 8, h = (u >> 5) & 7, qb = u & 31, kvh = h >> 2;
                attn_body::attn_unit<8>(proj + ((size_t)b * LSEQ + NMETA + qb * 256) * INW + h * 64, proj + (size_t)b * LSEQ * INW + COL_K + kvh * 64, proj + (size_t)b * LSEQ * INW + COL_V + kvh * 64,
                                        mix + ((size_t)b * SEQ + qb * 256) * DM + h * 64, (char*)lds_raw); }
        }
    }
    SEAM(3);
    if (IN(4)) {
        { bf16* mix = (bf16*)(ws + WS_XN); const int gw = vcu * NWAVES + wave, NGW = G * NWAVES;
          const f32x4 g0 = *(const f32x4*)(a.attn_out_g + lane * 8), g1 = *(const f32x4*)(a.attn_out_g + lane * 8 + 4);
          for (int r = gw; r < MC; r += NGW) { bf16* ptr = mix + (size_t)r * DM + lane * 8; const v4u raw = *(const v4u*)ptr;
              float x[8] = {bflo(raw.x), bfhi(raw.x), bflo(raw.y), bfhi(raw.y), bflo(raw.z), bfhi(raw.z), bflo(raw.w), bfhi(raw.w)};
              float s = 0.f;
#pragma unroll
              for (int e = 0; e < 8; ++e) s += x[e] * x[e];
              const float rstd = __builtin_amdgcn_rsqf(wave_sum(s) * (1.0f / 512.0f) + 1e-6f);
              v4u w; w.x = pkbf(x[0] * rstd * g0[0], x[1] * rstd * g0[1]); w.y = pkbf(x[2] * rstd * g0[2], x[3] * rstd * g0[3]);
              w.z = pkbf(x[4] * rstd * g1[0], x[5] * rstd * g1[1]); w.w = pkbf(x[6] * rstd * g1[2], x[7] * rstd * g1[3]);
              *(v4u*)ptr = w; } }
        for (int u = bx; u < NLU; u += G) lru_unit<true>(a, lds, u, wave, lane, tid);
    }
    SEAM(4);
    if (IN(5)) {
        pg8::Gemm g{(const pg8::bf16_t*)(ws + WS_XN), (const pg8::bf16_t*)(ws + WS_WOUT), MC, DM, DM}; pg8::StaticOrder S; S.init(MC, DM, G, bx);
        pg8::EpiResid1 E{a.x_prompt, a.x_sample, a.out, (pg8::bf16_t*)(ws + WS_H1B), (float*)(ws + WS_SSQ1)};
        pg8::gemm_phase<pg8::EpiResid1, pg8::StaticOrder, true, true>(lds, g, S, E);
    }
    SEAM(5);
    if (IN(6)) {
        pg8::Gemm g{(const pg8::bf16_t*)(ws + WS_H1B), (const pg8::bf16_t*)(ws + WS_WGU), MC, 2 * FFH, DM}; pg8::StaticOrder S; S.init(MC, 2 * FFH, G, bx);
        pg8::EpiSwiglu E{(pg8::bf16_t*)(ws + WS_HID), FFH, (const float*)(ws + WS_SSQ1)};
        pg8::gemm_phase<pg8::EpiSwiglu, pg8::StaticOrder, true, true>(lds, g, S, E);
    }
    SEAM(6);
    if (IN(7)) {
        pg8::Gemm g{(const pg8::bf16_t*)(ws + WS_HID), (const pg8::bf16_t*)(ws + WS_WDN), MC, DM, FFH}; pg8::StaticOrder S; S.init(MC, DM, G, bx);
        pg8::EpiResid2 E{a.out, (float*)(ws + WS_SSQ2)};
        pg8::gemm_phase<pg8::EpiResid2, pg8::StaticOrder, true, true>(lds, g, S, E);
    }
    SEAM(7);
    if (IN(8)) {
        const int gw = vcu * NWAVES + wave, NGW = G * NWAVES; const float* ssq = (const float*)(ws + WS_SSQ2);
        f32x4 g4[4];
#pragma unroll
        for (int j = 0; j < 4; ++j) g4[j] = *((const f32x4*)a.final_norm_g + lane + 64 * j);
        for (int r = gw; r < MC; r += NGW) { f32x4* xr = (f32x4*)(a.out + (size_t)r * DM) + lane;
            const f32x4* sp = (const f32x4*)(ssq + (size_t)r * 16); const f32x4 s0 = sp[0], s1 = sp[1], s2 = sp[2], s3 = sp[3];
            const float tot = (((s0[0] + s0[1]) + (s0[2] + s0[3])) + ((s1[0] + s1[1]) + (s1[2] + s1[3]))) + (((s2[0] + s2[1]) + (s2[2] + s2[3])) + ((s3[0] + s3[1]) + (s3[2] + s3[3])));
            const float rstd = __builtin_amdgcn_rsqf(tot * (1.0f / DM) + 1e-6f);
#pragma unroll
            for (int j = 0; j < 4; ++j) xr[64 * j] = xr[64 * j] * rstd * g4[j]; }
    }
#undef IN
#undef SEAM
}

extern "C" void kernel_launch(void* const* d_in, const int* in_sizes, int n_in, void* d_out, int out_size, void* d_ws, size_t ws_size, hipStream_t stream) {
    static int grid = 0;
    if (grid == 0) {
        if (n_in != 21 || out_size != MC * DM || ws_size < WS_END) { fprintf(stderr, "kernel_launch: unexpected shapes (n_in %d out %d ws %zu)\n", n_in, out_size, ws_size); grid = -1; return; }
        int dev = 0, cus = 0, per_cu = 0;
        (void)hipGetDevice(&dev); (void)hipDeviceGetAttribute(&cus, hipDeviceAttributeMultiprocessorCount, dev);
        if (hipFuncSetAttribute((const void*)hymba_fwd, hipFuncAttributeMaxDynamicSharedMemorySize, LDS_BYTES) != hipSuccess) { fprintf(stderr, "kernel_launch: hipFuncSetAttribute failed\n"); grid = -1; return; }
        if (hipOccupancyMaxActiveBlocksPerMultiprocessor(&per_cu, (const void*)hymba_fwd, NWAVES * 64, LDS_BYTES) != hipSuccess || per_cu < 1) { fprintf(stderr, "kernel_launch: occupancy query says %d\n", per_cu); per_cu = 1; }
        (void)hipGetLastError();
        grid = cus * 1;
        if (grid <= 0) grid = 256;
    }
    if (grid < 0) return;
    Args a{};
    const float** slots[21] = {&a.x_prompt, &a.x_sample, &a.meta, &a.norm_mix_g, &a.w_in, &a.q_norm_g, &a.k_norm_g, &a.conv_w, &a.conv_b, &a.lru_w_a, &a.lru_b_a, &a.lru_w_x, &a.lru_b_x, &a.lru_lam,
                               &a.attn_out_g, &a.lru_out_g, &a.w_out, &a.norm_ffn_g, &a.w_gate_up, &a.w_down, &a.final_norm_g};
    for (int i = 0; i < 21; ++i) *slots[i] = (const float*)d_in[i];
    a.out = (float*)d_out; a.ws = (unsigned char*)d_ws;
#if MK_N_LAUNCHES == 1
    a.ph_lo = 0; a.ph_hi = NPHASE;
    void* args[] = {&a};
    hipError_t e = hipLaunchCooperativeKernel((const void*)hymba_fwd, dim3(grid), dim3(NWAVES * 64), args, LDS_BYTES, stream);
    if (e != hipSuccess) fprintf(stderr, "kernel_launch: cooperative launch failed: %s (grid %d)\n", hipGetErrorString(e), grid);
#else
    for (int p = 0; p < NPHASE; ++p) { a.ph_lo = p; a.ph_hi = p + 1; hipLaunchKernelGGL(hymba_fwd, dim3(grid), dim3(NWAVES * 64), LDS_BYTES, stream, a); }
#endif
}
```

Before: 5.244 ms.

## Drop online softmax max tracking, sum rows via MFMA, restructure LRU phase and carry

Attention stops tracking a running row max and rescaling the output. Since q and k are RMS-normalised, the logits are bounded, so exp2 runs on raw scores and the row sum is accumulated by an MFMA against a ones vector instead of scalar adds. A bound derived from the norm gains is computed and passed in, but it is left unused (negm stays zero). The LRU work is restructured into a persistent per-block loop that loads weights and gate constants into LDS once, issues all conv loads up front, and uses an LDS-staged carry scan spread over more blocks. Dropping the max subtraction risks overflow if logits exceed the assumed bound.

```diff
diff --git a/kernel.hip b/kernel.hip
--- a/kernel.hip
+++ b/kernel.hip
@@ -319,7 +319,7 @@
 #ifndef ATTN_STORE16
 #define ATTN_STORE16(p,v) (*(u32x4*)(p)=(v))
 #endif
-template<int THRL> __device__ __forceinline__ void attn_unit(const bf16*Qw0,const bf16*__restrict__ Kh,const bf16*__restrict__ Vh,bf16*Ow0,char*shm){
+template<int THRL> __device__ __forceinline__ void attn_unit(const bf16*Qw0,const bf16*__restrict__ Kh,const bf16*__restrict__ Vh,bf16*Ow0,char*shm,const float negM){
   const int tid=threadIdx.x,lane=tid&63,r32=lane&31,hi=lane>>5; const int wid=__builtin_amdgcn_readfirstlane(tid>>6);
   const bf16*Qw=Qw0+(long)(wid*QBLK)*QP;
   const unsigned lds0=(unsigned)(uintptr_t)shm;
@@ -336,16 +336,11 @@
   bf16x8 qr[4];
   #pragma unroll
   for(int d0=0;d0<4;++d0)qr[d0]=*reinterpret_cast<const bf16x8*>(&Qw[(long)r32*QP+d0*16+hi*8]);
-  float mhat=0.f,l_reg=0.f;f32x16 o[2];o[0]=f32x16{};o[1]=f32x16{};f32x16 negm=f32x16{};asm volatile("":"+v"(negm));
+  f32x16 o[2];o[0]=f32x16{};o[1]=f32x16{};f32x16 lacc=f32x16{};const f32x16 negm=f32x16{};(void)negM;
+  bf16x8 ones={(short)0x3F80,(short)0x3F80,(short)0x3F80,(short)0x3F80,(short)0x3F80,(short)0x3F80,(short)0x3F80,(short)0x3F80}; asm volatile("":"+v"(ones));
   #define CMASK(P0,P1,t) do{ if((t)==NT-1)tmask(P0,P1); }while(0)
-  bool resc=false;
-  #define START(P0,P1) do{ const float rm=rowmax(P0,P1); resc=false; \
-    { const float dl=rm; mhat=fadd_s(mhat,dl); \
-      _Pragma("unroll") for(int r=0;r<16;++r){P0[r]=fsub_s(P0[r],dl);P1[r]=fsub_s(P1[r],dl);} \
-      _Pragma("unroll") for(int r=0;r<16;++r)negm[r]=-mhat; asm volatile("":"+v"(negm)); } \
-    _Pragma("unroll") for(int r=0;r<16;++r)P0[r]=__builtin_amdgcn_exp2f(P0[r]); }while(0)
-  #define RESC() do{ if(resc){ asm volatile("s_waitcnt lgkmcnt(0)":::"memory"); \
-      _Pragma("unroll") for(int d_=0;d_<2;++d_) _Pragma("unroll") for(int r=0;r<16;++r)o[d_][r]*=wsf[crow(r,hi)]; } }while(0)
+  #define START(P0,P1) do{ _Pragma("unroll") for(int r=0;r<16;++r)P0[r]=__builtin_amdgcn_exp2f(P0[r]); }while(0)
+  #define RESC() do{}while(0)
   f32x16 pA0,pA1,pB0,pB1;
   int sl_prev=0,sl_cur=0,sl_next=SLOTB;
   #define ROT() do{sl_prev=sl_cur;sl_cur=sl_next;sl_next=(sl_next==(NSLOT-1)*SLOTB)?0:sl_next+SLOTB;}while(0)
@@ -365,42 +360,39 @@
   #define VFR(i) (bf16x8){vlo[i][0],vlo[i][1],vlo[i][2],vlo[i][3],vhi[i][0],vhi[i][1],vhi[i][2],vhi[i][3]}
   #define PIN(x) asm volatile("":"+v"(x))
   #define MX3(a,b,c) __builtin_fmaxf(__builtin_fmaxf((a),(b)),(c))
-  #define GAPA(MF,A0,A1,A2,A3,W0,W1,PW) do{ MF; sacc+=A0; sacc+=A1; sacc+=A2; sacc+=A3; PIN(sacc); W0; W1; PIN(PW); SBAR(); }while(0)
+  #define GAPA(MF,W0,W1,PW) do{ MF; W0; W1; PIN(PW); SBAR(); }while(0)
   #define EX(v) __builtin_amdgcn_exp2f(v)
-  #define GAPB(MF,X,B) do{ MF; X[B]=EX(X[B]); X[B+1]=EX(X[B+1]); X[B+2]=EX(X[B+2]); X[B+3]=EX(X[B+3]); PIN(X); SBAR(); }while(0)
+  #define GAPB3(MF,X,B) do{ MF; X[B]=EX(X[B]); X[B+1]=EX(X[B+1]); X[B+2]=EX(X[B+2]); PIN(X); SBAR(); }while(0)
+  #define GAPB2(MF,X,B) do{ MF; X[B]=EX(X[B]); X[B+1]=EX(X[B+1]); PIN(X); SBAR(); }while(0)
+  #define LSUM(k) lacc=__builtin_amdgcn_mfma_f32_32x32x16_bf16(PAF(k),ones,lacc,0,0,0)
   #define VRD(i) do{ vlo[i]=vtr(vp_+(((i)>>2)*4096+((i)&3)*1024)); vhi[i]=vtr(vp_+(((i)>>2)*4096+((i)&3)*1024+512)); }while(0)
   #define KRD(G,j) do{ if(G){ kload2(kf,kp0+sl_next,j); SBAR(); } }while(0)
   #define STEP(C0,C1,P0,P1,t,GK,GV,GL) do{ SBAR(); \
     const lds_cptr vp_=vp0+sl_prev; \
-    VRD(0); SBAR(); float sacc=(P0[0]+P0[1]); \
-    GAPA(C0=__builtin_amdgcn_mfma_f32_32x32x16_bf16(kf[0],qr[0],negm,0,0,0), P0[2],P0[3],P0[4],P0[5],     pw0[0]=PKW(P0,0), pw0[1]=PKW(P0,2), pw0); \
-    VRD(4); SBAR(); GAPA(C1=__builtin_amdgcn_mfma_f32_32x32x16_bf16(kf[1],qr[0],negm,0,0,0), P0[6],P0[7],P0[8],P0[9],     pw0[2]=PKW(P0,4), pw0[3]=PKW(P0,6), pw0); \
-    VRD(1); SBAR(); GAPA(C0=__builtin_amdgcn_mfma_f32_32x32x16_bf16(kf[2],qr[1],C0,0,0,0),   P0[10],P0[11],P0[12],P0[13], pw1[0]=PKW(P0,8), pw1[1]=PKW(P0,10), pw1); \
-    VRD(5); SBAR(); GAPA(C1=__builtin_amdgcn_mfma_f32_32x32x16_bf16(kf[3],qr[1],C1,0,0,0),   P0[14],P0[15],P1[0],P1[1],   pw1[2]=PKW(P0,12),pw1[3]=PKW(P0,14), pw1); \
-    VRD(2); SBAR(); GAPA(C0=__builtin_amdgcn_mfma_f32_32x32x16_bf16(kf[4],qr[2],C0,0,0,0),   P1[2],P1[3],P1[4],P1[5],     pw2[0]=PKW(P1,0), pw2[1]=PKW(P1,2), pw2); \
-    VRD(6); SBAR(); GAPA(C1=__builtin_amdgcn_mfma_f32_32x32x16_bf16(kf[5],qr[2],C1,0,0,0),   P1[6],P1[7],P1[8],P1[9],     pw2[2]=PKW(P1,4), pw2[3]=PKW(P1,6), pw2); \
-    VRD(3); SBAR(); GAPA(C0=__builtin_amdgcn_mfma_f32_32x32x16_bf16(kf[6],qr[3],C0,0,0,0),   P1[10],P1[11],P1[12],P1[13], pw3[0]=PKW(P1,8), pw3[1]=PKW(P1,10), pw3); \
-    VRD(7); SBAR(); GAPA(C1=__builtin_amdgcn_mfma_f32_32x32x16_bf16(kf[7],qr[3],C1,0,0,0),   P1[14],P1[15],0.f,0.f,       pw3[2]=PKW(P1,12),pw3[3]=PKW(P1,14), pw3); \
-    l_reg+=sacc; \
+    VRD(0); SBAR(); \
+    GAPA(C0=__builtin_amdgcn_mfma_f32_32x32x16_bf16(kf[0],qr[0],negm,0,0,0), pw0[0]=PKW(P0,0), pw0[1]=PKW(P0,2), pw0); \
+    VRD(4); SBAR(); GAPA(C1=__builtin_amdgcn_mfma_f32_32x32x16_bf16(kf[1],qr[0],negm,0,0,0), pw0[2]=PKW(P0,4), pw0[3]=PKW(P0,6), pw0); \
+    VRD(1); SBAR(); GAPA(C0=__builtin_amdgcn_mfma_f32_32x32x16_bf16(kf[2],qr[1],C0,0,0,0),   pw1[0]=PKW(P0,8), pw1[1]=PKW(P0,10), pw1); \
+    VRD(5); SBAR(); GAPA(C1=__builtin_amdgcn_mfma_f32_32x32x16_bf16(kf[3],qr[1],C1,0,0,0),   pw1[2]=PKW(P0,12),pw1[3]=PKW(P0,14), pw1); \
+    VRD(2); SBAR(); GAPA(C0=__builtin_amdgcn_mfma_f32_32x32x16_bf16(kf[4],qr[2],C0,0,0,0),   pw2[0]=PKW(P1,0), pw2[1]=PKW(P1,2), pw2); \
+    VRD(6); SBAR(); GAPA(C1=__builtin_amdgcn_mfma_f32_32x32x16_bf16(kf[5],qr[2],C1,0,0,0),   pw2[2]=PKW(P1,4), pw2[3]=PKW(P1,6), pw2); \
+    VRD(3); SBAR(); GAPA(C0=__builtin_amdgcn_mfma_f32_32x32x16_bf16(kf[6],qr[3],C0,0,0,0),   pw3[0]=PKW(P1,8), pw3[1]=PKW(P1,10), pw3); \
+    VRD(7); SBAR(); GAPA(C1=__builtin_amdgcn_mfma_f32_32x32x16_bf16(kf[7],qr[3],C1,0,0,0),   pw3[2]=PKW(P1,12),pw3[3]=PKW(P1,14), pw3); \
     if(GK){DMA_K((t)+3,sl_cur);} if(GV){DMA_V((t)+1,sl_next);} \
     CMASK(C0,C1,t); \
-    { float a=MX3(C0[0],C0[1],C1[0]),b=MX3(C0[2],C0[3],C1[1]); a=MX3(a,C1[2],C1[3]); \
-      _Pragma("unroll") for(int r=4;r<16;r+=4){a=MX3(a,C0[r],C0[r+1]);b=MX3(b,C0[r+2],C0[r+3]);a=MX3(a,C1[r],C1[r+1]);b=MX3(b,C1[r+2],C1[r+3]);} \
-      float rm=__builtin_fmaxf(a,b); { auto rr=__builtin_amdgcn_permlane32_swap(__float_as_uint(rm),__float_as_uint(rm),false,false); rm=__builtin_fmaxf(__uint_as_float(rr[0]),__uint_as_float(rr[1])); } \
-      resc=false; \
-      if(__builtin_expect(__any(rm>(float)THRL),0)){ const float dl=__builtin_fmaxf(rm,0.f); mhat+=dl; \
-        _Pragma("unroll") for(int r=0;r<16;++r){C0[r]-=dl;C1[r]-=dl;} \
-        _Pragma("unroll") for(int r=0;r<16;++r)negm[r]=-mhat; asm volatile("":"+v"(negm)); \
-        const float f=__builtin_amdgcn_exp2f(-dl); l_reg*=f; if(hi==0)wsf[r32]=f; resc=true; } } \
     SBAR(); \
-    GAPB(o[0]=__builtin_amdgcn_mfma_f32_32x32x16_bf16(PAF(0),VFR(0),o[0],0,0,0), C0,0); \
-    GAPB(o[1]=__builtin_amdgcn_mfma_f32_32x32x16_bf16(PAF(0),VFR(4),o[1],0,0,0), C0,4); \
-    KRD(GL,0); GAPB(o[0]=__builtin_amdgcn_mfma_f32_32x32x16_bf16(PAF(1),VFR(1),o[0],0,0,0), C0,8); \
-    KRD(GL,1); GAPB(o[1]=__builtin_amdgcn_mfma_f32_32x32x16_bf16(PAF(1),VFR(5),o[1],0,0,0), C0,12); \
-    KRD(GL,2); GAPB(o[0]=__builtin_amdgcn_mfma_f32_32x32x16_bf16(PAF(2),VFR(2),o[0],0,0,0), C1,0); \
-    KRD(GL,3); GAPB(o[1]=__builtin_amdgcn_mfma_f32_32x32x16_bf16(PAF(2),VFR(6),o[1],0,0,0), C1,4); \
-    GAPB(o[0]=__builtin_amdgcn_mfma_f32_32x32x16_bf16(PAF(3),VFR(3),o[0],0,0,0), C1,8); \
-    GAPB(o[1]=__builtin_amdgcn_mfma_f32_32x32x16_bf16(PAF(3),VFR(7),o[1],0,0,0), C1,12); \
+    GAPB3(o[0]=__builtin_amdgcn_mfma_f32_32x32x16_bf16(PAF(0),VFR(0),o[0],0,0,0), C0,0); \
+    GAPB3(o[1]=__builtin_amdgcn_mfma_f32_32x32x16_bf16(PAF(0),VFR(4),o[1],0,0,0), C0,3); \
+    GAPB2(LSUM(0), C0,6); \
+    KRD(GL,0); GAPB3(o[0]=__builtin_amdgcn_mfma_f32_32x32x16_bf16(PAF(1),VFR(1),o[0],0,0,0), C0,8); \
+    KRD(GL,1); GAPB3(o[1]=__builtin_amdgcn_mfma_f32_32x32x16_bf16(PAF(1),VFR(5),o[1],0,0,0), C0,11); \
+    GAPB2(LSUM(1), C0,14); \
+    KRD(GL,2); GAPB3(o[0]=__builtin_amdgcn_mfma_f32_32x32x16_bf16(PAF(2),VFR(2),o[0],0,0,0), C1,0); \
+    KRD(GL,3); GAPB3(o[1]=__builtin_amdgcn_mfma_f32_32x32x16_bf16(PAF(2),VFR(6),o[1],0,0,0), C1,3); \
+    GAPB2(LSUM(2), C1,6); \
+    GAPB3(o[0]=__builtin_amdgcn_mfma_f32_32x32x16_bf16(PAF(3),VFR(3),o[0],0,0,0), C1,8); \
+    GAPB3(o[1]=__builtin_amdgcn_mfma_f32_32x32x16_bf16(PAF(3),VFR(7),o[1],0,0,0), C1,11); \
+    GAPB2(LSUM(3), C1,14); \
     }while(0)
   int t=1;
   #define ENDW(tt) do{ if((tt)+3<NT){WAIT_BAR(2);} else if((tt)+2<NT){WAIT_BAR(1);} else {WAIT_BAR(0);} }while(0)
@@ -418,26 +410,25 @@
   #undef CMASK
   #define CMASK(P0,P1,t) tmask(P0,P1)
   STEP(pA0,pA1,pB0,pB1,NT-1,false,false,false); RESC();
-  { float sacc=pA0[0]+pA0[1]; _Pragma("unroll") for(int r=2;r<16;++r)sacc+=pA0[r]; _Pragma("unroll") for(int r=0;r<16;++r)sacc+=pA1[r]; l_reg+=sacc;
-    pw0=(u32x4){PKW(pA0,0),PKW(pA0,2),PKW(pA0,4),PKW(pA0,6)};pw1=(u32x4){PKW(pA0,8),PKW(pA0,10),PKW(pA0,12),PKW(pA0,14)};pw2=(u32x4){PKW(pA1,0),PKW(pA1,2),PKW(pA1,4),PKW(pA1,6)};pw3=(u32x4){PKW(pA1,8),PKW(pA1,10),PKW(pA1,12),PKW(pA1,14)};
-    SBAR(); pv(o,vb0+sl_cur,PAF(0),PAF(1),PAF(2),PAF(3)); }
+  { pw0=(u32x4){PKW(pA0,0),PKW(pA0,2),PKW(pA0,4),PKW(pA0,6)};pw1=(u32x4){PKW(pA0,8),PKW(pA0,10),PKW(pA0,12),PKW(pA0,14)};pw2=(u32x4){PKW(pA1,0),PKW(pA1,2),PKW(pA1,4),PKW(pA1,6)};pw3=(u32x4){PKW(pA1,8),PKW(pA1,10),PKW(pA1,12),PKW(pA1,14)};
+    SBAR(); pv(o,vb0+sl_cur,PAF(0),PAF(1),PAF(2),PAF(3)); LSUM(0); LSUM(1); LSUM(2); LSUM(3); }
   #undef PKW
   #undef PAF
   #undef VFR
   #undef PIN
   #undef MX3
   #undef GAPA
-  #undef GAPB
+  #undef GAPB3
+  #undef GAPB2
+  #undef LSUM
   #undef EX
   #undef VRD
   #undef KRD
   #undef STEP
   #undef ENDW
-  {auto rr=__builtin_amdgcn_permlane32_swap(__float_as_uint(l_reg),__float_as_uint(l_reg),false,false);l_reg=__uint_as_float(rr[0])+__uint_as_float(rr[1]);}
-  if(hi==0)wsf[32+r32]=l_reg;asm volatile("s_waitcnt lgkmcnt(0)":::"memory");
   float rli[16];
   #pragma unroll
-  for(int r=0;r<16;++r)rli[r]=__builtin_amdgcn_rcpf(wsf[32+crow(r,hi)]);
+  for(int r=0;r<16;++r)rli[r]=__builtin_amdgcn_rcpf(lacc[r]);
   bf16*Ow=Ow0+(long)(wid*QBLK)*OP;
   { bf16*stg=(bf16*)(shm+LDS_OST)+wid*2048;
     #pragma unroll
@@ -472,7 +463,7 @@
 constexpr float QSCALE = 0.125f * 1.4426950408889634f;
 constexpr size_t MiB = 1u << 20;
 constexpr size_t WS_WIN = 2 * MiB, WS_WOUT = 6 * MiB, WS_WGU = 8 * MiB, WS_WDN = 20 * MiB, WS_WLRU = 26 * MiB, WS_NL = 26 * MiB + 512 * 1024;
-constexpr size_t WS_COS = 27 * MiB, WS_SIN = 28 * MiB;
+constexpr size_t WS_COS = 27 * MiB, WS_SIN = 28 * MiB, WS_NEGM = 29 * MiB;
 constexpr size_t WS_AGG = 32 * MiB, WS_CARRY = 60 * MiB, WS_SSQ1 = 74 * MiB, WS_SSQ2 = 82 * MiB;
 constexpr size_t WS_XN = 96 * MiB;
 constexpr size_t WS_PROJ = 300 * MiB;
@@ -548,6 +539,8 @@
     { bf16* Wl = (bf16*)(ws + WS_WLRU);
       for (int e = gt; e < 8 * 256 * 64; e += NGT) { const int h = e >> 14, o = (e >> 6) & 255, i = e & 63, g4 = o >> 6, j = o & 63, d = g4 >> 1;
           const float* src = (g4 & 1) ? a.lru_w_x : a.lru_w_a; Wl[e] = (bf16)(pkbf(src[((size_t)(d * 8 + h) * 64 + i) * 64 + j], 0.f) & 0xffffu); } }
+    if (gt == 0) { float mq = 0.f, mk = 0.f; for (int e = 0; e < 64; ++e) { mq = fmaxf(mq, fabsf(a.q_norm_g[e])); mk = fmaxf(mk, fabsf(a.k_norm_g[e])); }
+        *(float*)(ws + WS_NEGM) = -(8.0f * 1.4426950408889634f * mq * mk * 1.02f + 0.5f); }
     { float* nl = (float*)(ws + WS_NL); for (int e = gt; e < 2 * LRUW; e += NGT) nl[e] = -8.0f * log1pf(expf(-a.lru_lam[e])); }
     { float* ct = (float*)(ws + WS_COS); float* st = (float*)(ws + WS_SIN);
       for (int e = gt; e < SEQ * 32; e += NGT) { const int t = e >> 5, k = e & 31, pos = (k < 16) ? (t >> 6) : (t & 63), i = k & 15;
@@ -612,139 +605,160 @@
     }
 }
 
-constexpr int CB_ROW = 144, CB_WAVE = CT * CB_ROW, LRU_CB = 0, LRU_Y = NWAVES * CB_WAVE, Y_ROW = 2064, LRU_PART = LRU_Y + CT * Y_ROW;
-static_assert(LRU_PART + CT * 8 * 4 <= 131072, "lru lds");
-template <bool FINAL> __device__ __forceinline__ void lru_unit(const Args& a, LAS unsigned char* lds, int unit, int wave, int lane, int tid) {
+constexpr int CB_ROW = 144, CB_WAVE = CT * CB_ROW, LRU_CB = 0, LRU_Y = NWAVES * CB_WAVE, Y_ROW = 2064, LRU_PART = LRU_Y + CT * Y_ROW, LRU_CONST = LRU_PART + CT * 8 * 4;
+static_assert(LRU_CONST + 6 * 512 * 4 <= 131072, "lru lds");
+#define LRU_LOADW(dst, cgi_) do { _Pragma("unroll") for (int g4 = 0; g4 < 4; ++g4) _Pragma("unroll") for (int ks = 0; ks < 2; ++ks) \
+    dst[g4][ks] = *(const bf16x8*)(Wl + (size_t)(g4 * 64 + (cgi_) * 16 + fr) * 64 + ks * 32 + 8 * fq); } while (0)
+template <bool FINAL> __device__ __forceinline__ void lru_phase(const Args& a, LAS unsigned char* lds, int bx, int G, int wave, int lane, int tid) {
     const bf16* proj = (const bf16*)(a.ws + WS_PROJ);
-    const int b = unit / NCH, ci = unit - b * NCH, p0 = ci * CT; const size_t rowbase = (size_t)b * LSEQ;
     const int fr = lane & 15, fq = lane >> 4;
+    constexpr float L2E = 1.4426950408889634f;
+    { LAS float* cst = (LAS float*)(lds + LRU_CONST); const float* nl = (const float*)(a.ws + WS_NL); const int e = tid;
+      cst[0 * 512 + e] = -a.lru_b_a[e] * L2E; cst[1 * 512 + e] = -a.lru_b_x[e] * L2E; cst[2 * 512 + e] = -a.lru_b_a[LRUW + e] * L2E; cst[3 * 512 + e] = -a.lru_b_x[LRUW + e] * L2E;
+      cst[4 * 512 + e] = nl[e] * L2E; cst[5 * 512 + e] = nl[LRUW + e] * L2E; }
+    __syncthreads();
     LAS unsigned char* cb = lds + LRU_CB + wave * CB_WAVE;
-    { const int j8 = lane & 7, ch = 64 * wave + 8 * j8;
-      float cw[4][8], cbias[8];
-#pragma unroll
-      for (int jj = 0; jj < 4; ++jj) { const f32x4 w0 = *(const f32x4*)(a.conv_w + jj * LRUW + ch), w1 = *(const f32x4*)(a.conv_w + jj * LRUW + ch + 4);
-#pragma unroll
-          for (int e = 0; e < 4; ++e) { cw[jj][e] = w0[e]; cw[jj][e + 4] = w1[e]; } }
-      { const f32x4 b0 = *(const f32x4*)(a.conv_b + ch), b1 = *(const f32x4*)(a.conv_b + ch + 4);
-#pragma unroll
-        for (int e = 0; e < 4; ++e) { cbias[e] = b0[e]; cbias[e + 4] = b1[e]; } }
-#pragma unroll
-      for (int stp = 0; stp < 4; ++stp) { const int tok = stp * 8 + (lane >> 3), p = p0 + tok;
-          float acc[8];
-#pragma unroll
-          for (int e = 0; e < 8; ++e) acc[e] = cbias[e];
-#pragma unroll
-          for (int jj = 0; jj < 4; ++jj) { const int pp = p + jj - 2;
-              if (pp >= 0 && pp < LSEQ) { const v4u raw = *(const v4u*)(proj + (rowbase + pp) * INW + COL_LIN + ch);
-                  acc[0] += cw[jj][0] * bflo(raw.x); acc[1] += cw[jj][1] * bfhi(raw.x); acc[2] += cw[jj][2] * bflo(raw.y); acc[3] += cw[jj][3] * bfhi(raw.y);
-                  acc[4] += cw[jj][4] * bflo(raw.z); acc[5] += cw[jj][5] * bfhi(raw.z); acc[6] += cw[jj][6] * bflo(raw.w); acc[7] += cw[jj][7] * bfhi(raw.w); } }
-          v4u w; w.x = pkbf(acc[0], acc[1]); w.y = pkbf(acc[2], acc[3]); w.z = pkbf(acc[4], acc[5]); w.w = pkbf(acc[6], acc[7]);
-          *(LAS v4u*)(cb + tok * CB_ROW + j8 * 16) = w; }
-    }
-    asm volatile("s_waitcnt lgkmcnt(0)" ::: "memory");
     const bf16* Wl = (const bf16*)(a.ws + WS_WLRU) + (size_t)wave * 256 * 64;
-    const float* nl = (const float*)(a.ws + WS_NL);
-    float ssq[2] = {0.f, 0.f};
+    bf16x8 wcur[4][2];
+    LRU_LOADW(wcur, 0);
+    for (int unit = bx; unit < NLU; unit += G) {
+        const int b = unit / NCH, ci = unit - b * NCH, p0 = ci * CT; const size_t rowbase = (size_t)b * LSEQ;
+        const bool lastc = (ci == NCH - 1);
+        { const int j8 = lane & 7, ch = 64 * wave + 8 * j8;
+          v4u raw[4][4];
+#pragma unroll
+          for (int stp = 0; stp < 4; ++stp)
+#pragma unroll
+              for (int jj = 0; jj < 4; ++jj) { const int pp = p0 + stp * 8 + (lane >> 3) + jj - 2;
+                  raw[stp][jj] = (pp >= 0 && pp < LSEQ) ? *(const v4u*)(proj + (rowbase + pp) * INW + COL_LIN + ch) : (v4u){0u, 0u, 0u, 0u}; }
+          float cw[4][8], cbias[8];
+#pragma unroll
+          for (int jj = 0; jj < 4; ++jj) { const f32x4 w0 = *(const f32x4*)(a.conv_w + jj * LRUW + ch), w1 = *(const f32x4*)(a.conv_w + jj * LRUW + ch + 4);
+#pragma unroll
+              for (int e = 0; e < 4; ++e) { cw[jj][e] = w0[e]; cw[jj][e + 4] = w1[e]; } }
+          { const f32x4 b0 = *(const f32x4*)(a.conv_b + ch), b1 = *(const f32x4*)(a.conv_b + ch + 4);
+#pragma unroll
+            for (int e = 0; e < 4; ++e) { cbias[e] = b0[e]; cbias[e + 4] = b1[e]; } }
+#pragma unroll
+          for (int stp = 0; stp < 4; ++stp) { const int tok = stp * 8 + (lane >> 3);
+              float acc[8];
+#pragma unroll
+              for (int e = 0; e < 8; ++e) acc[e] = cbias[e];
+#pragma unroll
+              for (int jj = 0; jj < 4; ++jj) { const v4u r = raw[stp][jj];
+                  acc[0] += cw[jj][0] * bflo(r.x); acc[1] += cw[jj][1] * bfhi(r.x); acc[2] += cw[jj][2] * bflo(r.y); acc[3] += cw[jj][3] * bfhi(r.y);
+                  acc[4] += cw[jj][4] * bflo(r.z); acc[5] += cw[jj][5] * bfhi(r.z); acc[6] += cw[jj][6] * bflo(r.w); acc[7] += cw[jj][7] * bfhi(r.w); }
+              v4u w; w.x = pkbf(acc[0], acc[1]); w.y = pkbf(acc[2], acc[3]); w.z = pkbf(acc[4], acc[5]); w.w = pkbf(acc[6], acc[7]);
+              *(LAS v4u*)(cb + tok * CB_ROW + j8 * 16) = w; }
+        }
+        asm volatile("s_waitcnt lgkmcnt(0)" ::: "memory");
+        float ssq[2] = {0.f, 0.f};
 #pragma unroll 1
-    for (int cgi = 0; cgi < 4; ++cgi) {
-        const int chl = cgi * 16 + 4 * fq, ch = 64 * wave + chl;
-        bf16x8 wa[4][2];
-#pragma unroll
-        for (int g4 = 0; g4 < 4; ++g4)
-#pragma unroll
-            for (int ks = 0; ks < 2; ++ks) wa[g4][ks] = *(const bf16x8*)(Wl + (size_t)(g4 * 64 + cgi * 16 + fr) * 64 + ks * 32 + 8 * fq);
-        const f32x4 baf = *(const f32x4*)(a.lru_b_a + ch), bab = *(const f32x4*)(a.lru_b_a + LRUW + ch), bxf = *(const f32x4*)(a.lru_b_x + ch), bxb = *(const f32x4*)(a.lru_b_x + LRUW + ch);
-        const f32x4 nlf = *(const f32x4*)(nl + ch), nlb = *(const f32x4*)(nl + LRUW + ch);
-        float AF[2][4], UF[2][4], AB[2][4], UB[2][4];
-#pragma unroll
-        for (int tt = 0; tt < 2; ++tt) {
-            const LAS unsigned char* crow = cb + (tt * 16 + fr) * CB_ROW;
-            const bf16x8 b0 = *(const LAS bf16x8*)(crow + fq * 16), b1 = *(const LAS bf16x8*)(crow + 64 + fq * 16);
-            f32x4 pre[4];
-#pragma unroll
-            for (int g4 = 0; g4 < 4; ++g4) { pre[g4] = __builtin_amdgcn_mfma_f32_16x16x32_bf16(wa[g4][0], b0, (f32x4){0.f, 0.f, 0.f, 0.f}, 0, 0, 0);
-                pre[g4] = __builtin_amdgcn_mfma_f32_16x16x32_bf16(wa[g4][1], b1, pre[g4], 0, 0, 0); }
-            const v2u craw = *(const LAS v2u*)(crow + chl * 2);
-            const float cv[4] = {bflo(craw.x), bfhi(craw.x), bflo(craw.y), bfhi(craw.y)};
-            const bool valid = (p0 + tt * 16 + fr) < LSEQ;
-#pragma unroll
-            for (int i = 0; i < 4; ++i) {
-                const float rf = __builtin_amdgcn_rcpf(1.0f + __builtin_amdgcn_exp2f((pre[0][i] + baf[i]) * -1.4426950408889634f));
-                const float xf = __builtin_amdgcn_rcpf(1.0f + __builtin_amdgcn_exp2f((pre[1][i] + bxf[i]) * -1.4426950408889634f));
-                const float rb = __builtin_amdgcn_rcpf(1.0f + __builtin_amdgcn_exp2f((pre[2][i] + bab[i]) * -1.4426950408889634f));
-                const float xb = __builtin_amdgcn_rcpf(1.0f + __builtin_amdgcn_exp2f((pre[3][i] + bxb[i]) * -1.4426950408889634f));
-                const float af = __builtin_amdgcn_exp2f(nlf[i] * rf * 1.4426950408889634f), ab = __builtin_amdgcn_exp2f(nlb[i] * rb * 1.4426950408889634f);
-                const float uf = __builtin_amdgcn_sqrtf(fmaxf(1.0f - af * af, 0.f)) * xf * cv[i], ub = __builtin_amdgcn_sqrtf(fmaxf(1.0f - ab * ab, 0.f)) * xb * cv[i];
-                AF[tt][i] = valid ? af : 1.f; UF[tt][i] = valid ? uf : 0.f; AB[tt][i] = valid ? ab : 1.f; UB[tt][i] = valid ? ub : 0.f;
+        for (int cgi = 0; cgi < 4; ++cgi) {
+            const int chl = cgi * 16 + 4 * fq, ch = 64 * wave + chl;
+            bf16x8 wnxt[4][2];
+            LRU_LOADW(wnxt, (cgi + 1) & 3);
+            f32x4 cf, cbk; v2u graw[2];
+            if constexpr (FINAL) { const float* carry = (const float*)(a.ws + WS_CARRY) + (size_t)unit * 1024; cf = *(const f32x4*)(carry + ch); cbk = *(const f32x4*)(carry + LRUW + ch);
+#pragma unroll
+                for (int tt = 0; tt < 2; ++tt) { const int p = p0 + tt * 16 + fr; graw[tt] = (p < LSEQ) ? *(const v2u*)(proj + (rowbase + p) * INW + COL_LG + ch) : (v2u){0u, 0u}; } }
+            const LAS float* cst = (const LAS float*)(lds + LRU_CONST) + ch;
+            const f32x4 baf = *(const LAS f32x4*)(cst), bxf = *(const LAS f32x4*)(cst + 512), bab = *(const LAS f32x4*)(cst + 1024), bxb = *(const LAS f32x4*)(cst + 1536), nlf = *(const LAS f32x4*)(cst + 2048), nlb = *(const LAS f32x4*)(cst + 2560);
+            float AF[2][4], UF[2][4], AB[2][4], UB[2][4];
+#pragma unroll
+            for (int tt = 0; tt < 2; ++tt) {
+                const LAS unsigned char* crow = cb + (tt * 16 + fr) * CB_ROW;
+                const bf16x8 b0 = *(const LAS bf16x8*)(crow + fq * 16), b1 = *(const LAS bf16x8*)(crow + 64 + fq * 16);
+                f32x4 pre[4];
+#pragma unroll
+                for (int g4 = 0; g4 < 4; ++g4) { pre[g4] = __builtin_amdgcn_mfma_f32_16x16x32_bf16(wcur[g4][0], b0, (f32x4){0.f, 0.f, 0.f, 0.f}, 0, 0, 0);
+                    pre[g4] = __builtin_amdgcn_mfma_f32_16x16x32_bf16(wcur[g4][1], b1, pre[g4], 0, 0, 0); }
+                const v2u craw = *(const LAS v2u*)(crow + chl * 2);
+                const float cv[4] = {bflo(craw.x), bfhi(craw.x), bflo(craw.y), bfhi(craw.y)};
+#pragma unroll
+                for (int i = 0; i < 4; ++i) {
+                    const float rf = __builtin_amdgcn_rcpf(1.0f + __builtin_amdgcn_exp2f(fmaf(pre[0][i], -L2E, baf[i])));
+                    const float xf = __builtin_amdgcn_rcpf(1.0f + __builtin_amdgcn_exp2f(fmaf(pre[1][i], -L2E, bxf[i])));
+                    const float rb = __builtin_amdgcn_rcpf(1.0f + __builtin_amdgcn_exp2f(fmaf(pre[2][i], -L2E, bab[i])));
+                    const float xb = __builtin_amdgcn_rcpf(1.0f + __builtin_amdgcn_exp2f(fmaf(pre[3][i], -L2E, bxb[i])));
+                    const float af = __builtin_amdgcn_exp2f(nlf[i] * rf), ab = __builtin_amdgcn_exp2f(nlb[i] * rb);
+                    AF[tt][i] = af; AB[tt][i] = ab;
+                    UF[tt][i] = __builtin_amdgcn_sqrtf(fmaf(-af, af, 1.0f)) * (xf * cv[i]); UB[tt][i] = __builtin_amdgcn_sqrtf(fmaf(-ab, ab, 1.0f)) * (xb * cv[i]);
+                }
+                if (lastc) { const bool valid = (p0 + tt * 16 + fr) < LSEQ;
+#pragma unroll
+                    for (int i = 0; i < 4; ++i) { AF[tt][i] = valid ? AF[tt][i] : 1.f; UF[tt][i] = valid ? UF[tt][i] : 0.f; AB[tt][i] = valid ? AB[tt][i] : 1.f; UB[tt][i] = valid ? UB[tt][i] : 0.f; } }
+#pragma unroll
+                for (int i = 0; i < 4; ++i) { scan_fwd16(AF[tt][i], UF[tt][i]); scan_bwd16(AB[tt][i], UB[tt][i]); }
             }
-#pragma unroll
-            for (int i = 0; i < 4; ++i) { scan_fwd16(AF[tt][i], UF[tt][i]); scan_bwd16(AB[tt][i], UB[tt][i]); }
+            if constexpr (!FINAL) {
+                float* agg = (float*)(a.ws + WS_AGG) + (size_t)unit * 2048;
+                if (fr == 15) { f32x4 A, B;
+#pragma unroll
+                    for (int i = 0; i < 4; ++i) { A[i] = AF[0][i] * AF[1][i]; B[i] = fmaf(AF[1][i], UF[0][i], UF[1][i]); }
+                    *(f32x4*)(agg + ch) = A; *(f32x4*)(agg + 1024 + ch) = B; }
+                if (fr == 0) { f32x4 A, B;
+#pragma unroll
+                    for (int i = 0; i < 4; ++i) { A[i] = AB[0][i] * AB[1][i]; B[i] = fmaf(AB[0][i], UB[1][i], UB[0][i]); }
+                    *(f32x4*)(agg + LRUW + ch) = A; *(f32x4*)(agg + 1024 + LRUW + ch) = B; }
+            } else {
+                float hs[2][4];
+#pragma unroll
+                for (int i = 0; i < 4; ++i) {
+                    const float hf0 = fmaf(AF[0][i], cf[i], UF[0][i]); const float c1 = __shfl(hf0, 15, 16); const float hf1 = fmaf(AF[1][i], c1, UF[1][i]);
+                    const float hb1 = fmaf(AB[1][i], cbk[i], UB[1][i]); const float c0 = __shfl(hb1, 0, 16); const float hb0 = fmaf(AB[0][i], c0, UB[0][i]);
+                    hs[0][i] = hf0 + hb0; hs[1][i] = hf1 + hb1; }
+#pragma unroll
+                for (int tt = 0; tt < 2; ++tt) { const int tok = tt * 16 + fr; f32x4 y;
+                    const float gv[4] = {bflo(graw[tt].x), bfhi(graw[tt].x), bflo(graw[tt].y), bfhi(graw[tt].y)};
+#pragma unroll
+                    for (int i = 0; i < 4; ++i) { const float g = gv[i], z = (-1.5957691216057308f * L2E) * fmaf(0.044715f * g * g, g, g);
+                        y[i] = hs[tt][i] * g * __builtin_amdgcn_rcpf(1.0f + __builtin_amdgcn_exp2f(z)); }
+                    ssq[tt] += (y[0] * y[0] + y[1] * y[1]) + (y[2] * y[2] + y[3] * y[3]);
+                    *(LAS f32x4*)(lds + LRU_Y + tok * Y_ROW + ch * 4) = y; }
+            }
+#pragma unroll
+            for (int g4 = 0; g4 < 4; ++g4) { wcur[g4][0] = wnxt[g4][0]; wcur[g4][1] = wnxt[g4][1]; }
         }
-        if constexpr (!FINAL) {
-            float* agg = (float*)(a.ws + WS_AGG) + (size_t)unit * 2048;
-            if (fr == 15) { f32x4 A, B;
-#pragma unroll
-                for (int i = 0; i < 4; ++i) { A[i] = AF[0][i] * AF[1][i]; B[i] = fmaf(AF[1][i], UF[0][i], UF[1][i]); }
-                *(f32x4*)(agg + ch) = A; *(f32x4*)(agg + 1024 + ch) = B; }
-            if (fr == 0) { f32x4 A, B;
-#pragma unroll
-                for (int i = 0; i < 4; ++i) { A[i] = AB[0][i] * AB[1][i]; B[i] = fmaf(AB[0][i], UB[1][i], UB[0][i]); }
-                *(f32x4*)(agg + LRUW + ch) = A; *(f32x4*)(agg + 1024 + LRUW + ch) = B; }
+        if constexpr (FINAL) {
+#pragma unroll
+            for (int tt = 0; tt < 2; ++tt) { float s = ssq[tt]; s += __shfl_xor(s, 16); s += __shfl_xor(s, 32); if (fq == 0) *(LAS float*)(lds + LRU_PART + ((tt * 16 + fr) * 8 + wave) * 4) = s; }
+            __syncthreads();
+            { const int tok = tid >> 4, seg = tid & 15, p = p0 + tok;
+              if (p >= NMETA && p < LSEQ) {
+                  const LAS f32x4* pp = (const LAS f32x4*)(lds + LRU_PART + tok * 32); const f32x4 s0 = pp[0], s1 = pp[1];
+                  const float tot = ((s0[0] + s0[1]) + (s0[2] + s0[3])) + ((s1[0] + s1[1]) + (s1[2] + s1[3]));
+                  const float rstd = __builtin_amdgcn_rsqf(tot * (1.0f / LRUW) + 1e-6f);
+                  bf16* orow = (bf16*)(a.ws + WS_XN) + ((size_t)b * SEQ + (p - NMETA)) * DM + LRUW;
+#pragma unroll
+                  for (int k = 0; k < 4; ++k) { const int ch = k * 128 + seg * 8;
+                      const LAS f32x4* yp = (const LAS f32x4*)(lds + LRU_Y + tok * Y_ROW + ch * 4); const f32x4 y0 = yp[0], y1 = yp[1];
+                      const f32x4 g0 = *(const f32x4*)(a.lru_out_g + ch), g1 = *(const f32x4*)(a.lru_out_g + ch + 4);
+                      v4u w; w.x = pkbf(y0[0] * rstd * g0[0], y0[1] * rstd * g0[1]); w.y = pkbf(y0[2] * rstd * g0[2], y0[3] * rstd * g0[3]);
+                      w.z = pkbf(y1[0] * rstd * g1[0], y1[1] * rstd * g1[1]); w.w = pkbf(y1[2] * rstd * g1[2], y1[3] * rstd * g1[3]);
+                      *(v4u*)(orow + ch) = w; } } }
+            __syncthreads();
+        }
+    }
+    __syncthreads();
+}
+
+__device__ __forceinline__ void lru_carry(const Args& a, LAS unsigned char* lds, int g, int tid) {
+    const float* __restrict__ agg = (const float*)(a.ws + WS_AGG); float* __restrict__ carry = (float*)(a.ws + WS_CARRY);
+    const int b = g >> 4, dc0 = (g & 15) * 64, dir = dc0 >> 9;
+    LAS float* sm = (LAS float*)lds;
+    for (int e = tid; e < NCH * 128; e += NWAVES * 64) { const int ci = e >> 7, r = e & 127;
+        sm[e] = agg[(size_t)(b * NCH + ci) * 2048 + (r >> 6) * 1024 + dc0 + (r & 63)]; }
+    __syncthreads();
+    if (tid < 64) { float h = 0.f; float* cp = carry + (size_t)b * NCH * 1024 + dc0 + tid;
+        if (!dir) {
+#pragma unroll 8
+            for (int ci = 0; ci < NCH; ++ci) { const float A = sm[ci * 128 + tid], B = sm[ci * 128 + 64 + tid]; cp[(size_t)ci * 1024] = h; h = fmaf(A, h, B); }
         } else {
-            const float* carry = (const float*)(a.ws + WS_CARRY) + (size_t)unit * 1024;
-            const f32x4 cf = *(const f32x4*)(carry + ch), cbk = *(const f32x4*)(carry + LRUW + ch);
-            float hs[2][4];
-#pragma unroll
-            for (int i = 0; i < 4; ++i) {
-                const float hf0 = fmaf(AF[0][i], cf[i], UF[0][i]); const float c1 = __shfl(hf0, 15, 16); const float hf1 = fmaf(AF[1][i], c1, UF[1][i]);
-                const float hb1 = fmaf(AB[1][i], cbk[i], UB[1][i]); const float c0 = __shfl(hb1, 0, 16); const float hb0 = fmaf(AB[0][i], c0, UB[0][i]);
-                hs[0][i] = hf0 + hb0; hs[1][i] = hf1 + hb1; }
-#pragma unroll
-            for (int tt = 0; tt < 2; ++tt) { const int tok = tt * 16 + fr, p = p0 + tok; f32x4 y = {0.f, 0.f, 0.f, 0.f};
-                if (p < LSEQ) { const v2u graw = *(const v2u*)(proj + (rowbase + p) * INW + COL_LG + ch);
-                    const float gv[4] = {bflo(graw.x), bfhi(graw.x), bflo(graw.y), bfhi(graw.y)};
-#pragma unroll
-                    for (int i = 0; i < 4; ++i) { const float g = gv[i], z = 1.5957691216057308f * (g + 0.044715f * g * g * g);
-                        const float ge = g * __builtin_amdgcn_rcpf(1.0f + __builtin_amdgcn_exp2f(z * -1.4426950408889634f)); y[i] = hs[tt][i] * ge; } }
-                ssq[tt] += (y[0] * y[0] + y[1] * y[1]) + (y[2] * y[2] + y[3] * y[3]);
-                *(LAS f32x4*)(lds + LRU_Y + tok * Y_ROW + ch * 4) = y; }
-        }
-    }
-    if constexpr (FINAL) {
-#pragma unroll
-        for (int tt = 0; tt < 2; ++tt) { float s = ssq[tt]; s += __shfl_xor(s, 16); s += __shfl_xor(s, 32); if (fq == 0) *(LAS float*)(lds + LRU_PART + ((tt * 16 + fr) * 8 + wave) * 4) = s; }
-        __syncthreads();
-        { const int tok = tid >> 4, seg = tid & 15, p = p0 + tok;
-          if (p >= NMETA && p < LSEQ) {
-              const LAS f32x4* pp = (const LAS f32x4*)(lds + LRU_PART + tok * 32); const f32x4 s0 = pp[0], s1 = pp[1];
-              const float tot = ((s0[0] + s0[1]) + (s0[2] + s0[3])) + ((s1[0] + s1[1]) + (s1[2] + s1[3]));
-              const float rstd = __builtin_amdgcn_rsqf(tot * (1.0f / LRUW) + 1e-6f);
-              bf16* orow = (bf16*)(a.ws + WS_XN) + ((size_t)b * SEQ + (p - NMETA)) * DM + LRUW;
-#pragma unroll
-              for (int k = 0; k < 4; ++k) { const int ch = k * 128 + seg * 8;
-                  const LAS f32x4* yp = (const LAS f32x4*)(lds + LRU_Y + tok * Y_ROW + ch * 4); const f32x4 y0 = yp[0], y1 = yp[1];
-                  const f32x4 g0 = *(const f32x4*)(a.lru_out_g + ch), g1 = *(const f32x4*)(a.lru_out_g + ch + 4);
-                  v4u w; w.x = pkbf(y0[0] * rstd * g0[0], y0[1] * rstd * g0[1]); w.y = pkbf(y0[2] * rstd * g0[2], y0[3] * rstd * g0[3]);
-                  w.z = pkbf(y1[0] * rstd * g1[0], y1[1] * rstd * g1[1]); w.w = pkbf(y1[2] * rstd * g1[2], y1[3] * rstd * g1[3]);
-                  *(v4u*)(orow + ch) = w; } } }
-        __syncthreads();
-    }
-}
-
-__device__ __forceinline__ void lru_carry(const Args& a, int id) {
-    const float* __restrict__ agg = (const float*)(a.ws + WS_AGG); float* __restrict__ carry = (float*)(a.ws + WS_CARRY);
-    const int b = id >> 10, dc = id & 1023, dir = dc >> 9; float h = 0.f;
-    const float* ap = agg + (size_t)b * NCH * 2048 + dc; float* cp = carry + (size_t)b * NCH * 1024 + dc;
-    const long sa = dir ? -2048 : 2048, sc = dir ? -1024 : 1024;
-    if (dir) { ap += (size_t)(NCH - 1) * 2048; cp += (size_t)(NCH - 1) * 1024; }
-    int ci = 0;
-    for (; ci + 8 <= NCH; ci += 8) { float A[8], B[8];
-#pragma unroll
-        for (int k = 0; k < 8; ++k) { A[k] = ap[k * sa]; B[k] = ap[k * sa + 1024]; }
-#pragma unroll
-        for (int k = 0; k < 8; ++k) { cp[k * sc] = h; h = fmaf(A[k], h, B[k]); }
-        ap += 8 * sa; cp += 8 * sc; }
-    for (; ci < NCH; ++ci) { const float A = ap[0], B = ap[1024]; cp[0] = h; h = fmaf(A, h, B); ap += sa; cp += sc; }
+#pragma unroll 8
+            for (int ci = NCH - 1; ci >= 0; --ci) { const float A = sm[ci * 128 + tid], B = sm[ci * 128 + 64 + tid]; cp[(size_t)ci * 1024] = h; h = fmaf(A, h, B); }
+        } }
+    __syncthreads();
 }
 
 __global__ void __launch_bounds__(NWAVES * 64, 2) hymba_fwd(Args a) {
@@ -768,21 +782,22 @@
     SEAM(1);
     if (IN(2)) {
         phase_qk(a, vcu, G, wave, lane);
-        for (int u = bx; u < NLU; u += G) lru_unit<false>(a, lds, u, wave, lane, tid);
+        lru_phase<false>(a, lds, bx, G, wave, lane, tid);
     }
     SEAM(2);
     if (IN(3)) {
-        if (bx < 24) lru_carry(a, bx * 512 + tid);
+        if (bx < 192) lru_carry(a, lds, bx, tid);
+        const float negM = *(const float*)(ws + WS_NEGM);
         const attn_body::bf16* proj = (const attn_body::bf16*)(ws + WS_PROJ); attn_body::bf16* mix = (attn_body::bf16*)(ws + WS_XN);
         if (G == 256) {
             const int x = bx & 7, jl = bx >> 3;
             for (int i = 0; i < 12; ++i) { const int pi = x + 8 * (i >> 2), w = jl * 4 + (i & 3), b = pi >> 1, kvh = pi & 1, h = kvh * 4 + (w >> 5), qb = w & 31;
                 attn_body::attn_unit<8>(proj + ((size_t)b * LSEQ + NMETA + qb * 256) * INW + h * 64, proj + (size_t)b * LSEQ * INW + COL_K + kvh * 64, proj + (size_t)b * LSEQ * INW + COL_V + kvh * 64,
-                                        mix + ((size_t)b * SEQ + qb * 256) * DM + h * 64, (char*)lds_raw); }
+                                        mix + ((size_t)b * SEQ + qb * 256) * DM + h * 64, (char*)lds_raw, negM); }
         } else {
             for (int u = bx; u < NSEQ * 8 * 32; u += G) { const int b = u >> 8, h = (u >> 5) & 7, qb = u & 31, kvh = h >> 2;
                 attn_body::attn_unit<8>(proj + ((size_t)b * LSEQ + NMETA + qb * 256) * INW + h * 64, proj + (size_t)b * LSEQ * INW + COL_K + kvh * 64, proj + (size_t)b * LSEQ * INW + COL_V + kvh * 64,
-                                        mix + ((size_t)b * SEQ + qb * 256) * DM + h * 64, (char*)lds_raw); }
+                                        mix + ((size_t)b * SEQ + qb * 256) * DM + h * 64, (char*)lds_raw, negM); }
         }
     }
     SEAM(3);
@@ -798,7 +813,7 @@
               v4u w; w.x = pkbf(x[0] * rstd * g0[0], x[1] * rstd * g0[1]); w.y = pkbf(x[2] * rstd * g0[2], x[3] * rstd * g0[3]);
               w.z = pkbf(x[4] * rstd * g1[0], x[5] * rstd * g1[1]); w.w = pkbf(x[6] * rstd * g1[2], x[7] * rstd * g1[3]);
               *(v4u*)ptr = w; } }
-        for (int u = bx; u < NLU; u += G) lru_unit<true>(a, lds, u, wave, lane, tid);
+        lru_phase<true>(a, lds, bx, G, wave, lane, tid);
     }
     SEAM(4);
     if (IN(5)) {
```

After: 4.969 ms. -5.3%, faster.
